# Kernel tuning notes

Measured on AMD Instinct MI355X. Metric: run time of the kernel, lower is better.

The kernel has to match this reference:

```python
"""One layer of a bidirectional hybrid retention / gated-DeltaNet diffusion backbone, run for a
context pass and a denoising step that share the same weights.

Inputs:
  x_prompt  (BATCH, SEQ, D_MODEL)          context tokens of BATCH new requests
  x_sample  (DEC_BATCH, DEC_SEQ, D_MODEL)  noisy latent tokens, flattened grid (rows = DEC_SEQ // GRID_W)
  c         (DEC_BATCH, D_MODEL)           conditioning vector of each denoising request
  state_ret (DEC_BATCH, DEPTH, 2, RET_HEADS, RET_DK, RET_DV)  cached final context retention states [fwd, bwd]
  state_dn  (DEC_BATCH, DEPTH, 2, DN_HEADS, DN_DK, DN_DV)     cached final context gated-delta states [fwd, bwd]
  c_ctx     (D_MODEL,)                     learned constant modulation vector for context tokens
  remaining arrays: per-layer weights with a leading DEPTH axis.
Returns the tuple (y_prompt, y_sample, new_state_ret, new_state_dn):
  y_prompt      (BATCH, SEQ, D_MODEL)       context stream after the last layer
  y_sample      (DEC_BATCH, DEC_SEQ, D_MODEL) latent stream after the last layer
  new_state_ret (BATCH, DEPTH, 2, RET_HEADS, RET_DK, RET_DV)  final context retention states [fwd, bwd]
  new_state_dn  (BATCH, DEPTH, 2, DN_HEADS, DN_DK, DN_DV)     final context gated-delta states [fwd, bwd]
"""
import jax
import jax.numpy as jnp
from jax import lax
import numpy as np

D_MODEL = 1024
BATCH = 16
SEQ = 256
DEPTH = 1
DEC_BATCH = 4
DEC_SEQ = 2048

GRID_W = 64
CHUNK = 64
RET_HEADS = 4
RET_DK = 128
RET_DV = 256
DN_HEADS = 4
DN_DK = 128
DN_DV = 256
CONV_WIDTH = 3
ROPE_BASE = 10000.0
EPS = 1e-6
D_FF = (((8 * D_MODEL + 2) // 3) + 255) // 256 * 256
RET_QK = RET_HEADS * RET_DK
RET_VW = RET_HEADS * RET_DV
DN_QK = DN_HEADS * DN_DK
DN_VW = DN_HEADS * DN_DV
DN_CONV_CH = 2 * DN_QK + DN_VW
IN_WIDTHS = (RET_QK, RET_QK, RET_VW, RET_VW, DN_QK, DN_QK, DN_VW, DN_VW, 2 * DN_HEADS, 2 * DN_HEADS, D_MODEL, D_MODEL)
IN_COLS = 2 * RET_QK + 2 * RET_VW + 2 * DN_QK + 2 * DN_VW + 4 * DN_HEADS + 2 * D_MODEL


def _split_cols(t, widths):
    idx, acc = [], 0
    for w in widths[:-1]:
        acc += w
        idx.append(acc)
    return jnp.split(t, idx, axis=-1)


def _rmsnorm(x, w):
    xf = x.astype(jnp.float32)
    y = xf * lax.rsqrt(jnp.mean(xf * xf, axis=-1, keepdims=True) + EPS)
    return (y * w.astype(jnp.float32)).astype(x.dtype)


def _l2norm(x):
    xf = x.astype(jnp.float32)
    return xf * lax.rsqrt(jnp.sum(xf * xf, axis=-1, keepdims=True) + EPS)


def _flip(t):
    return t[:, ::-1]


def _to_chunks(t):
    B, L = t.shape[:2]
    t = t.reshape((B, L // CHUNK, CHUNK) + t.shape[2:])
    perm = (1, 0, 3, 2) + tuple(range(4, t.ndim))
    return jnp.transpose(t, perm)


def _from_chunks(t):
    n, B, H, C, d = t.shape
    return jnp.transpose(t, (1, 0, 3, 2, 4)).reshape(B, n * C, H, d)


def _grid_rope(L):
    rows = L // GRID_W
    row_idx = jnp.repeat(jnp.arange(rows, dtype=jnp.float32), GRID_W)
    col_idx = (jnp.arange(L) % GRID_W).astype(jnp.float32)
    n_freq = RET_DK // 4
    freqs = ROPE_BASE ** (-jnp.arange(n_freq, dtype=jnp.float32) / n_freq)
    ang = jnp.concatenate([row_idx[:, None] * freqs, col_idx[:, None] * freqs], axis=-1)
    return jnp.cos(ang), jnp.sin(ang)


def _apply_rope(x, cos, sin):
    xp = x.astype(jnp.float32).reshape(x.shape[:-1] + (x.shape[-1] // 2, 2))
    x0, x1 = xp[..., 0], xp[..., 1]
    c, s = cos[None, :, None, :], sin[None, :, None, :]
    out = jnp.stack([x0 * c - x1 * s, x0 * s + x1 * c], axis=-1)
    return out.reshape(x.shape).astype(x.dtype)


def _short_conv(x, w):
    C = x.shape[-1]
    pad = CONV_WIDTH // 2
    return lax.conv_general_dilated(x, w[:, None, :].astype(x.dtype), window_strides=(1,), padding=[(pad, pad)], dimension_numbers=('NWC', 'WIO', 'NWC'), feature_group_count=C)


def _retention_chunked(q, k, v, log_gamma, s0):
    '''Chunkwise-recurrent retention, one direction.
    q, k: (B, L, H, DK); v: (B, L, H, DV); log_gamma: (H,); s0: (B, H, DK, DV).
    S_t = gamma S_{t-1} + k_t v_t^T,  o_t = q_t S_t.  Returns o (B, L, H, DV) f32, final S f32.'''
    qc, kc, vc = (_to_chunks(t.astype(jnp.float32)) for t in (q, k, v))
    pos = jnp.arange(CHUNK, dtype=jnp.float32)
    diff = pos[:, None] - pos[None, :]
    lower = diff >= 0
    lg = log_gamma.astype(jnp.float32)[:, None, None]
    intra = jnp.where(lower, jnp.exp(lg * jnp.where(lower, diff, 0.0)), 0.0)
    q_dec = jnp.exp(lg[:, :, 0] * (pos + 1.0))
    k_dec = jnp.exp(lg[:, :, 0] * (CHUNK - 1.0 - pos))
    c_dec = jnp.exp(lg[:, 0, 0] * CHUNK)

    def step(S, inp):
        qi, ki, vi = inp
        scores = jnp.einsum('bhid,bhjd->bhij', qi, ki) * intra
        o = jnp.einsum('bhij,bhjv->bhiv', scores, vi) + jnp.einsum('bhid,bhdv->bhiv', qi, S) * q_dec[..., None]
        S = S * c_dec[:, None, None] + jnp.einsum('bhjd,bhjv->bhdv', ki * k_dec[..., None], vi)
        return S, o

    S, oc = lax.scan(step, s0.astype(jnp.float32), (qc, kc, vc))
    return _from_chunks(oc), S


def _gated_delta_chunked(q, k, v, beta, log_alpha, s0):
    '''Chunked gated delta rule, one direction (WY / UT form).
    q, k: (B, L, H, DK) l2-normalised; v: (B, L, H, DV); beta, log_alpha: (B, L, H); s0: (B, H, DK, DV).
    S_t = alpha_t (I - beta_t k_t k_t^T) S_{t-1} + beta_t k_t v_t^T,  o_t = S_t^T q_t.'''
    qc, kc, vc = (_to_chunks(t.astype(jnp.float32)) for t in (q, k, v))
    bc, ac = _to_chunks(beta.astype(jnp.float32)), _to_chunks(log_alpha.astype(jnp.float32))
    tril = jnp.tril(jnp.ones((CHUNK, CHUNK), dtype=bool))
    strict = jnp.tril(jnp.ones((CHUNK, CHUNK), dtype=bool), -1)
    eye = jnp.eye(CHUNK, dtype=jnp.float32)

    def step(S, inp):
        qi, ki, vi, bi, ai = inp
        g = jnp.cumsum(ai, axis=-1)
        decay = jnp.exp(jnp.where(tril, g[..., :, None] - g[..., None, :], -jnp.inf))
        kb = ki * bi[..., None]
        a_mat = eye + jnp.where(strict, jnp.einsum('bhid,bhjd->bhij', kb, ki) * decay, 0.0)
        u = lax.linalg.triangular_solve(a_mat, vi * bi[..., None], left_side=True, lower=True, unit_diagonal=True)
        w = lax.linalg.triangular_solve(a_mat, kb * jnp.exp(g)[..., None], left_side=True, lower=True, unit_diagonal=True)
        v_new = u - jnp.einsum('bhcd,bhdv->bhcv', w, S)
        scores = jnp.einsum('bhid,bhjd->bhij', qi, ki) * decay
        o = jnp.einsum('bhcd,bhdv->bhcv', qi * jnp.exp(g)[..., None], S) + jnp.einsum('bhij,bhjv->bhiv', scores, v_new)
        g_last = g[..., -1:]
        S = S * jnp.exp(g_last)[..., None] + jnp.einsum('bhcd,bhcv->bhdv', ki * jnp.exp(g_last - g)[..., None], v_new)
        return S, o

    S, oc = lax.scan(step, s0.astype(jnp.float32), (qc, kc, vc, bc, ac))
    return _from_chunks(oc), S


def _token_mixers(h, p, s_ret0, s_dn0, rope):
    '''Parallel retention and gated-DeltaNet branches from one combined projection, gated merge.'''
    B, L, _ = h.shape
    proj = h @ p['w_in']
    r_q, r_k, r_v, r_g, d_q, d_k, d_v, d_z, d_b, d_a, g_r, g_d = _split_cols(proj, IN_WIDTHS)

    rq = r_q.reshape(B, L, RET_HEADS, RET_DK) * (RET_DK ** -0.5)
    rk = r_k.reshape(B, L, RET_HEADS, RET_DK)
    rv = r_v.reshape(B, L, RET_HEADS, RET_DV)
    if rope is not None:
        rq = _apply_rope(rq, rope[0], rope[1])
        rk = _apply_rope(rk, rope[0], rope[1])
    log_gamma = jax.nn.log_sigmoid(p['ret_decay_logit'].astype(jnp.float32))
    o_f, sr_f = _retention_chunked(rq, rk, rv, log_gamma[0], s_ret0[:, 0])
    o_b, sr_b = _retention_chunked(_flip(rq), _flip(rk), _flip(rv), log_gamma[1], s_ret0[:, 1])
    o_r = o_f + _flip(o_b)
    mu = jnp.mean(o_r, axis=-1, keepdims=True)
    var = jnp.mean(jnp.square(o_r - mu), axis=-1, keepdims=True)
    o_r = (o_r - mu) * lax.rsqrt(var + EPS) * p['ret_gn_w'].astype(jnp.float32).reshape(RET_HEADS, RET_DV)
    y_r = (jax.nn.silu(r_g) * o_r.reshape(B, L, RET_VW).astype(h.dtype)) @ p['w_ret_o']

    qkv = jax.nn.silu(_short_conv(jnp.concatenate([d_q, d_k, d_v], axis=-1), p['conv_w']))
    dq, dk, dv = _split_cols(qkv, (DN_QK, DN_QK, DN_VW))
    dq = _l2norm(dq.reshape(B, L, DN_HEADS, DN_DK)) * (DN_DK ** -0.5)
    dk = _l2norm(dk.reshape(B, L, DN_HEADS, DN_DK))
    dv = dv.reshape(B, L, DN_HEADS, DN_DV)
    beta = jax.nn.sigmoid(d_b.astype(jnp.float32)).reshape(B, L, 2, DN_HEADS)
    log_alpha = -jnp.exp(p['dn_a_log'].astype(jnp.float32)) * jax.nn.softplus(d_a.astype(jnp.float32).reshape(B, L, 2, DN_HEADS) + p['dn_dt_bias'].astype(jnp.float32))
    od_f, sd_f = _gated_delta_chunked(dq, dk, dv, beta[:, :, 0], log_alpha[:, :, 0], s_dn0[:, 0])
    od_b, sd_b = _gated_delta_chunked(_flip(dq), _flip(dk), _flip(dv), _flip(beta[:, :, 1]), _flip(log_alpha[:, :, 1]), s_dn0[:, 1])
    o_d = od_f + _flip(od_b)
    o_d = o_d * lax.rsqrt(jnp.mean(o_d * o_d, axis=-1, keepdims=True) + EPS) * p['dn_norm_w'].astype(jnp.float32)
    o_d = o_d * jax.nn.silu(d_z.astype(jnp.float32).reshape(B, L, DN_HEADS, DN_DV))
    y_d = o_d.reshape(B, L, DN_VW).astype(h.dtype) @ p['w_dn_o']

    merged = jax.nn.sigmoid(g_r) * y_r + jax.nn.sigmoid(g_d) * y_d
    out = merged @ p['w_out']
    return out, jnp.stack([sr_f, sr_b], axis=1), jnp.stack([sd_f, sd_b], axis=1)


def _layer(x, cond, s_ret0, s_dn0, rope, p):
    '''Sandwich-normed, adaLN-modulated mixer sub-layer then SwiGLU sub-layer.'''
    mod = (jax.nn.silu(cond) @ p['w_mod'] + p['b_mod'])[:, None, :]
    sh1, sc1, g1, sh2, sc2, g2 = jnp.split(mod, 6, axis=-1)
    nw = p['norm_w']
    h = _rmsnorm(x, nw[0]) * (1 + sc1) + sh1
    m, s_ret, s_dn = _token_mixers(h, p, s_ret0, s_dn0, rope)
    x = x + g1 * _rmsnorm(m, nw[1])
    h = _rmsnorm(x, nw[2]) * (1 + sc2) + sh2
    gate, up = jnp.split(h @ p['w_ffn_in'], 2, axis=-1)
    f = (jax.nn.silu(gate) * up) @ p['w_ffn_out']
    x = x + g2 * _rmsnorm(f, nw[3])
    return x, s_ret, s_dn


def setup_inputs(seed: int = 0) -> dict:
    key = jax.random.key(seed)
    ks = jax.random.split(key, 24)
    f32 = jnp.float32

    def nrm(k, shape, scale):
        return jax.random.normal(k, shape, f32) * scale

    heads_exp = 5.0 + jnp.arange(RET_HEADS, dtype=f32)
    ret_logit0 = jnp.log(jnp.exp2(heads_exp) - 1.0)
    dt = jnp.exp(jax.random.uniform(ks[12], (DEPTH, 2, DN_HEADS), f32, np.log(1e-3), np.log(1e-1)))
    return {
        'x_prompt': nrm(ks[0], (BATCH, SEQ, D_MODEL), 1.0),
        'x_sample': nrm(ks[1], (DEC_BATCH, DEC_SEQ, D_MODEL), 1.0),
        'c': nrm(ks[2], (DEC_BATCH, D_MODEL), 1.0),
        'state_ret': nrm(ks[3], (DEC_BATCH, DEPTH, 2, RET_HEADS, RET_DK, RET_DV), 0.1),
        'state_dn': nrm(ks[4], (DEC_BATCH, DEPTH, 2, DN_HEADS, DN_DK, DN_DV), 0.1),
        'c_ctx': nrm(ks[5], (D_MODEL,), 1.0),
        'w_mod': nrm(ks[6], (DEPTH, D_MODEL, 6 * D_MODEL), 0.5 * D_MODEL ** -0.5),
        'b_mod': nrm(ks[7], (DEPTH, 6 * D_MODEL), 0.02),
        'norm_w': 1.0 + nrm(ks[8], (DEPTH, 4, D_MODEL), 0.02),
        'w_in': nrm(ks[9], (DEPTH, D_MODEL, IN_COLS), D_MODEL ** -0.5),
        'conv_w': nrm(ks[10], (DEPTH, CONV_WIDTH, DN_CONV_CH), CONV_WIDTH ** -0.5),
        'ret_decay_logit': ret_logit0 + nrm(ks[11], (DEPTH, 2, RET_HEADS), 0.1),
        'ret_gn_w': 1.0 + nrm(ks[13], (DEPTH, RET_VW), 0.02),
        'dn_a_log': jnp.log(jax.random.uniform(ks[14], (DEPTH, 2, DN_HEADS), f32, 1.0, 16.0)),
        'dn_dt_bias': dt + jnp.log(-jnp.expm1(-dt)),
        'dn_norm_w': 1.0 + nrm(ks[15], (DEPTH, DN_DV), 0.02),
        'w_ret_o': nrm(ks[16], (DEPTH, RET_VW, D_MODEL), RET_VW ** -0.5),
        'w_dn_o': nrm(ks[17], (DEPTH, DN_VW, D_MODEL), DN_VW ** -0.5),
        'w_out': nrm(ks[18], (DEPTH, D_MODEL, D_MODEL), D_MODEL ** -0.5),
        'w_ffn_in': nrm(ks[19], (DEPTH, D_MODEL, 2 * D_FF), D_MODEL ** -0.5),
        'w_ffn_out': nrm(ks[20], (DEPTH, D_FF, D_MODEL), D_FF ** -0.5),
    }


def reference(x_prompt, x_sample, c, state_ret, state_dn, c_ctx, w_mod, b_mod, norm_w, w_in, conv_w, ret_decay_logit, ret_gn_w, dn_a_log, dn_dt_bias, dn_norm_w, w_ret_o, w_dn_o, w_out, w_ffn_in, w_ffn_out):
    rope = _grid_rope(x_sample.shape[1])
    ctx_cond = c_ctx[None, :]
    n_ctx = x_prompt.shape[0]
    zero_ret = jnp.zeros((n_ctx, 2, RET_HEADS, RET_DK, RET_DV), jnp.float32)
    zero_dn = jnp.zeros((n_ctx, 2, DN_HEADS, DN_DK, DN_DV), jnp.float32)
    y_prompt, y_sample = x_prompt, x_sample
    ret_states, dn_states = [], []
    for l in range(DEPTH):
        p = {'w_mod': w_mod[l], 'b_mod': b_mod[l], 'norm_w': norm_w[l], 'w_in': w_in[l], 'conv_w': conv_w[l],
             'ret_decay_logit': ret_decay_logit[l], 'ret_gn_w': ret_gn_w[l], 'dn_a_log': dn_a_log[l],
             'dn_dt_bias': dn_dt_bias[l], 'dn_norm_w': dn_norm_w[l], 'w_ret_o': w_ret_o[l], 'w_dn_o': w_dn_o[l],
             'w_out': w_out[l], 'w_ffn_in': w_ffn_in[l], 'w_ffn_out': w_ffn_out[l]}
        y_prompt, s_ret, s_dn = _layer(y_prompt, ctx_cond, zero_ret, zero_dn, None, p)
        ret_states.append(s_ret)
        dn_states.append(s_dn)
        y_sample, _, _ = _layer(y_sample, c, state_ret[:, l], state_dn[:, l], rope, p)
    new_state_ret = jnp.stack(ret_states, axis=1).astype(x_prompt.dtype)
    new_state_dn = jnp.stack(dn_states, axis=1).astype(x_prompt.dtype)
    return (y_prompt, y_sample, new_state_ret, new_state_dn)
```

## Files before the change

kernel.hip:

```cpp
#include <hip/hip_runtime.h>
#include <hip/hip_cooperative_groups.h>
#include <cstdio>
#include <cstdint>
namespace cg = cooperative_groups;

#define LAS __attribute__((address_space(3)))
typedef unsigned short bf16_t;
typedef short bf16x8 __attribute__((ext_vector_type(8)));
typedef float f32x4 __attribute__((ext_vector_type(4)));
typedef float f32x2 __attribute__((ext_vector_type(2)));
typedef unsigned u32x4 __attribute__((ext_vector_type(4)));
typedef unsigned u32x2 __attribute__((ext_vector_type(2)));

constexpr int D = 1024, MCTX = 4096, MLAT = 8192, MTOT = 12288, LCTX = 256, LLAT = 2048, NCTX = 16, NLAT = 4;
constexpr int NH = 4, DK = 128, DV = 256, DFF = 2816, INC = 8208;
constexpr float EPS = 1e-6f;
constexpr float QSCALE = 0.08838834764831845f;
constexpr int NTHREADS = 512, NWAVES = 8;
constexpr int LDS_BYTES = 135168;
constexpr int Q_RQ = 0, Q_RK = 512, Q_RV = 1024, Q_DQ = 2048, Q_DK = 2560, Q_DV = 3072, LDQ = 4096;
constexpr int G_RG = 0, G_DZ = 1024, G_GR = 2048, G_GD = 3072, LDG = 4096;
constexpr int C_RQ = 0, C_RG = 2048, C_DQ = 3072, C_DZ = 5120, C_DB = 6144, C_GR = 6160;

constexpr size_t MiB = 1u << 20;
constexpr size_t WS_MOD = 0;
constexpr size_t WS_ROPE = 128 * 1024;
constexpr size_t WS_BAR = 1152 * 1024;
constexpr size_t WS_BA = 1280 * 1024;
constexpr size_t WS_WQKV = 2 * MiB;
constexpr size_t WS_WGATE = 10 * MiB;
constexpr size_t WS_WRO = 18 * MiB, WS_WDO = 20 * MiB, WS_WOUT = 22 * MiB;
constexpr size_t WS_H = 24 * MiB;
constexpr size_t WS_QKV = 48 * MiB;
constexpr size_t WS_MATS_DN = 144 * MiB;
constexpr size_t WS_MATS_RT = 170 * MiB;
constexpr size_t WS_KB = 182 * MiB;
constexpr size_t WS_HALO = 194 * MiB;
constexpr size_t WS_O = 196 * MiB;
constexpr size_t WS_F1 = 8 * MiB;
constexpr size_t WS_END = 255 * MiB;
constexpr size_t WS_AR = 144 * MiB, WS_AD = 168 * MiB, WS_MERGED = 144 * MiB;
constexpr size_t WS_WF1 = 244 * MiB, WS_WF2 = 2 * MiB;

struct Params {
  const float* in[21];
  float* out;
  unsigned char* ws;
};
enum { I_XP = 0, I_XS, I_C, I_SRET, I_SDN, I_CCTX, I_WMOD, I_BMOD, I_NORMW, I_WIN, I_CONVW, I_DECAY, I_GNW, I_ALOG, I_DTB, I_DNW, I_WRO, I_WDO, I_WOUT, I_WF1, I_WF2 };

__device__ __forceinline__ float bf2f(unsigned short b) { return __uint_as_float((unsigned)b << 16); }
__device__ __forceinline__ unsigned f2bf(float f) { unsigned u = __float_as_uint(f); return (u + 0x7fffu + ((u >> 16) & 1u)) >> 16; }
typedef __bf16 bfx2_t __attribute__((ext_vector_type(2)));
__device__ __forceinline__ unsigned pk2(float lo, float hi) { const f32x2 t = {lo, hi}; return __builtin_bit_cast(unsigned, __builtin_convertvector(t, bfx2_t)); }
__device__ __forceinline__ unsigned cvt_pk_bf16(float lo, float hi) { return pk2(lo, hi); }

__device__ __forceinline__ float lo_bf(unsigned w) { return __uint_as_float(w << 16); }
__device__ __forceinline__ float hi_bf(unsigned w) { return __uint_as_float(w & 0xffff0000u); }
__device__ __forceinline__ float siluf(float x) { return x * __builtin_amdgcn_rcpf(1.f + __expf(-x)); }
__device__ __forceinline__ float sigmf(float x) { return __builtin_amdgcn_rcpf(1.f + __expf(-x)); }
__device__ __forceinline__ float softplusf(float x) { return x > 20.f ? x : log1pf(expf(x)); }
__device__ __forceinline__ float wave_sum(float v) {
#pragma unroll
  for (int o = 1; o < 64; o <<= 1) v += __shfl_xor(v, o);
  return v;
}
__device__ __forceinline__ int lane_id() { return (int)__builtin_amdgcn_mbcnt_hi(~0u, __builtin_amdgcn_mbcnt_lo(~0u, 0u)); }
__device__ __forceinline__ int cond_of_row(int m) { return m < MCTX ? 0 : 1 + (m - MCTX) / LLAT; }
__device__ __forceinline__ const float* xrow(const Params& p, int m) { return m < MCTX ? p.in[I_XP] + (size_t)m * D : p.in[I_XS] + (size_t)(m - MCTX) * D; }


__device__ __forceinline__ int lane_id();
#define XB_TMO      128
#define XB_XCNT(j)  (256  + 64 * (j))
#define XB_XSUB(j)  (1280 + 64 * (j))
#define XB_XGEN(j)  (2304 + 64 * (j))
#define XB_TOP      3328
#define XB_TOPGEN   3392
#define XCD_BAR_WORDS 3456
#define XB_SPIN_CAP (1u << 18)
__device__ __forceinline__ unsigned xb_ld(unsigned* p)              { return __hip_atomic_load(p, __ATOMIC_RELAXED, __HIP_MEMORY_SCOPE_AGENT); }
__device__ __forceinline__ unsigned xb_add(unsigned* p, unsigned v) { return __hip_atomic_fetch_add(p, v, __ATOMIC_RELAXED, __HIP_MEMORY_SCOPE_AGENT); }
__device__ __forceinline__ unsigned xb_xcc_id() { return (unsigned)__builtin_amdgcn_s_getreg((3 << 11) | 20) & 0xFu; }
#define XB_SPIN(cond, bar) do { unsigned _sp = 0; while (cond) { __builtin_amdgcn_s_sleep(1); \
    if ((++_sp & 255u) == 0u) { if (xb_ld(&(bar)[XB_TMO])) break; if (_sp > XB_SPIN_CAP) { atomicAdd(&(bar)[XB_TMO], 1u); break; } } } } while (0)
struct XcdBarrier { unsigned* bar; unsigned x; volatile LAS unsigned* st; };
__device__ __forceinline__ XcdBarrier xcd_barrier_post(unsigned* bar, volatile LAS unsigned* st) {
  XcdBarrier b; b.bar = bar; b.x = xb_xcc_id(); b.st = st;
  if (threadIdx.x == 0) (void)xb_add(&bar[XB_XCNT(b.x)], 1u);
  return b;
}
__device__ __forceinline__ void xcd_barrier_complete(unsigned* bar, unsigned x, unsigned& nloc, unsigned& nx) {
  const unsigned G = gridDim.x * gridDim.y * gridDim.z;
  unsigned sum, cnt, mine, sp = 0u;
  for (;;) {
    sum = 0u; cnt = 0u; mine = 0u;
#pragma unroll
    for (unsigned j = 0; j < 16; ++j) { const unsigned c = xb_ld(&bar[XB_XCNT(j)]); sum += c; cnt += (c > 0u) ? 1u : 0u; mine = (j == x) ? c : mine; }
    if (sum == G) break;
    __builtin_amdgcn_s_sleep(1);
    if ((++sp & 255u) == 0u) { if (xb_ld(&bar[XB_TMO])) break; if (sp > XB_SPIN_CAP) { atomicAdd(&bar[XB_TMO], 1u); break; } }
  }
  nloc = mine > 0u ? mine : 1u; nx = cnt > 0u ? cnt : 1u;
}
__device__ __forceinline__ void xcd_barrier(const XcdBarrier& b, const int wave) {
  asm volatile("s_waitcnt vmcnt(0)" ::: "memory");
  __syncthreads();
  if (wave == 0 && lane_id() == 0) {
    unsigned* bar = b.bar;
    __builtin_amdgcn_s_waitcnt(0);
    unsigned nloc = b.st[0], nx = b.st[1];
    if (nloc == 0u) { xcd_barrier_complete(bar, b.x, nloc, nx); b.st[0] = nloc; b.st[1] = nx; }
    const unsigned old = xb_add(&bar[XB_XSUB(b.x)], 1u);
    const unsigned gen = old / nloc;
    if (old + 1u == (gen + 1u) * nloc) {
      __builtin_amdgcn_fence(__ATOMIC_RELEASE, "agent");
      asm volatile("s_waitcnt vmcnt(0)" ::: "memory");
      const unsigned og = xb_add(&bar[XB_TOP], 1u);
      const unsigned tg = og / nx;
      if (og + 1u == (tg + 1u) * nx) xb_add(&bar[XB_TOPGEN], 1u);
      else XB_SPIN(xb_ld(&bar[XB_TOPGEN]) == tg, bar);
      __builtin_amdgcn_fence(__ATOMIC_ACQUIRE, "agent");
      xb_add(&bar[XB_XGEN(b.x)], 1u);
      asm volatile("s_waitcnt vmcnt(0)" ::: "memory");
    } else {
      XB_SPIN(xb_ld(&bar[XB_XGEN(b.x)]) == gen, bar);
      __builtin_amdgcn_fence(__ATOMIC_ACQUIRE, "agent");
      asm volatile("s_waitcnt vmcnt(0)" ::: "memory");
    }
  }
  __syncthreads();
}

namespace pg8 {
constexpr int BM = 256, BK = 64, HALF = 128, HTB = HALF * BK * 2, STAGE_BYTES = 8 * HTB, NXCD = 8, WGM = 8;
__host__ __device__ __forceinline__ int lds_byte(int r, int c) { const int st = (r >> 4) * 2 + (c >> 5), rr = r & 15, cc = c & 31, ob = rr * 64 + cc * 2; return st * 1024 + (ob ^ (((ob >> 9) & 1) << 5)); }
__host__ __device__ __forceinline__ void stage_rc(int b, int& R, int& C) { const int st = b / 1024, sb = b % 1024, swz = sb ^ (((sb >> 9) & 1) << 5); R = (st >> 1) * 16 + swz / 64; C = (st & 1) * 32 + (swz % 64) / 2; }
__host__ __device__ __forceinline__ int perm32(int rho) { const int n = rho >> 4, i = rho & 15; return 8 * (i >> 2) + 4 * n + (i & 3); }
struct Unit { int pm, pn; };
struct Gemm { const bf16_t* A; const bf16_t* Bt; int M, N, K; int ld; };
struct OneUnit {
  int pm, pn;
  __device__ __forceinline__ bool next(int i, Unit& u) const { if (i != 0) return false; u.pm = pm; u.pn = pn; return true; }
  __device__ __forceinline__ void a_ready(const Unit&) const {}
  __device__ __forceinline__ void done(const Unit&) const {}
};
struct StaticOrder {
  int nM, nN, nwg, G, c;
  __host__ __device__ void init(int M, int N, int G_, int c_) { nM = M / BM; nN = N / BM; nwg = nM * nN; G = G_; c = c_; }
  __host__ __device__ bool next(int i, Unit& u) const {
    const long L = (long)i * G + c; if (L >= nwg) return false;
    int wgid = (int)L; { const int q = nwg / NXCD, r = nwg % NXCD, xcd = wgid % NXCD, off = wgid / NXCD; wgid = (xcd < r ? xcd * (q + 1) : r * (q + 1) + (xcd - r) * q) + off; }
    const int nig = WGM * nN, gid = wgid / nig, fm = gid * WGM, gsz = (nM - fm) < WGM ? (nM - fm) : WGM;
    u.pm = fm + ((wgid % nig) % gsz); u.pn = (wgid % nig) / gsz; return true;
  }
  __device__ __forceinline__ void a_ready(const Unit&) const {}
  __device__ __forceinline__ void done(const Unit&) const {}
};

template <int MODE  > struct EpiBf16Act {
  static constexpr bool PERM = true, AFTER_DRAIN = false;
  bf16_t* O; int ldc;
  __device__ __forceinline__ void operator()(const f32x4 (&acc)[2][2][4][2], const Unit& u, int wr, int wc, int fr, int fq) const {
    const int row0 = u.pm * BM + wr * 64 + fr, col0 = u.pn * BM + wc * 32 + 8 * fq;
    const bool sg = u.pn >= 8;
#pragma unroll
    for (int ai = 0; ai < 2; ++ai)
#pragma unroll
      for (int m = 0; m < 4; ++m) { bf16_t* rowp = O + (size_t)(row0 + ai * HALF + m * 16) * ldc + col0;
#pragma unroll
        for (int bj = 0; bj < 2; ++bj) { f32x4 v0 = acc[ai][bj][m][0], v1 = acc[ai][bj][m][1];
          if (MODE == 1) {
#pragma unroll
            for (int i = 0; i < 4; ++i) { const float s0 = __builtin_amdgcn_rcpf(1.f + __expf(-v0[i])), s1 = __builtin_amdgcn_rcpf(1.f + __expf(-v1[i]));
              v0[i] = sg ? s0 : v0[i] * s0; v1[i] = sg ? s1 : v1[i] * s1; } }
          u32x4 w; w.x = cvt_pk_bf16(v0[0], v0[1]); w.y = cvt_pk_bf16(v0[2], v0[3]); w.z = cvt_pk_bf16(v1[0], v1[1]); w.w = cvt_pk_bf16(v1[2], v1[3]);
          *(u32x4*)(rowp + bj * HALF) = w; } }
  }
};
struct EpiQKV {
  static constexpr bool PERM = true, AFTER_DRAIN = false;
  bf16_t* O; int ldc; bf16_t* HALO;
  __device__ __forceinline__ void operator()(const f32x4 (&acc)[2][2][4][2], const Unit& u, int wr, int wc, int fr, int fq) const {
    const int row0 = u.pm * BM + wr * 64 + fr, col0 = u.pn * BM + wc * 32 + 8 * fq;
#pragma unroll
    for (int ai = 0; ai < 2; ++ai)
#pragma unroll
      for (int m = 0; m < 4; ++m) { const int row = row0 + ai * HALF + m * 16; bf16_t* rowp = O + (size_t)row * ldc + col0;
#pragma unroll
        for (int bj = 0; bj < 2; ++bj) { const f32x4 v0 = acc[ai][bj][m][0], v1 = acc[ai][bj][m][1];
          u32x4 w; w.x = cvt_pk_bf16(v0[0], v0[1]); w.y = cvt_pk_bf16(v0[2], v0[3]); w.z = cvt_pk_bf16(v1[0], v1[1]); w.w = cvt_pk_bf16(v1[2], v1[3]);
          *(u32x4*)(rowp + bj * HALF) = w;
          if (u.pn >= 8 && ((m == 0 && fr == 0) || (m == 3 && fr == 15)))
            *(u32x4*)(HALO + ((size_t)(row >> 6) * 2 + (m == 3 ? 1 : 0)) * 2048 + (col0 - 2048) + bj * HALF) = w; } }
  }
};
struct EpiGateMul {
  static constexpr bool PERM = true, AFTER_DRAIN = false;
  bf16_t* O; int ldc; const bf16_t* G; int ldg; const bf16_t* Add;
  __device__ __forceinline__ void operator()(const f32x4 (&acc)[2][2][4][2], const Unit& u, int wr, int wc, int fr, int fq) const {
    const int row0 = u.pm * BM + wr * 64 + fr, col0 = u.pn * BM + wc * 32 + 8 * fq;
#pragma unroll
    for (int ai = 0; ai < 2; ++ai)
#pragma unroll
      for (int m = 0; m < 4; ++m) { const size_t r = (size_t)(row0 + ai * HALF + m * 16);
#pragma unroll
        for (int bj = 0; bj < 2; ++bj) { const f32x4 v0 = acc[ai][bj][m][0], v1 = acc[ai][bj][m][1];
          const u32x4 g = *(const u32x4*)(G + r * ldg + col0 + bj * HALF);
          float o[8] = {v0[0] * lo_bf(g.x), v0[1] * hi_bf(g.x), v0[2] * lo_bf(g.y), v0[3] * hi_bf(g.y), v1[0] * lo_bf(g.z), v1[1] * hi_bf(g.z), v1[2] * lo_bf(g.w), v1[3] * hi_bf(g.w)};
          if (Add) { const u32x4 a = *(const u32x4*)(Add + r * ldc + col0 + bj * HALF);
            o[0] += lo_bf(a.x); o[1] += hi_bf(a.x); o[2] += lo_bf(a.y); o[3] += hi_bf(a.y); o[4] += lo_bf(a.z); o[5] += hi_bf(a.z); o[6] += lo_bf(a.w); o[7] += hi_bf(a.w); }
          u32x4 w; w.x = cvt_pk_bf16(o[0], o[1]); w.y = cvt_pk_bf16(o[2], o[3]); w.z = cvt_pk_bf16(o[4], o[5]); w.w = cvt_pk_bf16(o[6], o[7]);
          *(u32x4*)(O + r * ldc + col0 + bj * HALF) = w; } }
  }
};
struct EpiF32 {
  static constexpr bool PERM = false, AFTER_DRAIN = false;
  float* O; int ldc;
  __device__ __forceinline__ void operator()(const f32x4 (&acc)[2][2][4][2], const Unit& u, int wr, int wc, int fr, int fq) const {
    const int row0 = u.pm * BM + wr * 64 + fr, col0 = u.pn * BM + wc * 32 + 4 * fq;
#pragma unroll
    for (int ai = 0; ai < 2; ++ai)
#pragma unroll
      for (int m = 0; m < 4; ++m) { float* rowp = O + (size_t)(row0 + ai * HALF + m * 16) * ldc + col0;
#pragma unroll
        for (int bj = 0; bj < 2; ++bj)
#pragma unroll
          for (int n = 0; n < 2; ++n) *(f32x4*)(rowp + bj * HALF + n * 16) = acc[ai][bj][m][n]; }
  }
};
struct EpiSwiGLU {
  static constexpr bool PERM = true, AFTER_DRAIN = false;
  bf16_t* O; int ldc;
  __device__ __forceinline__ void operator()(const f32x4 (&acc)[2][2][4][2], const Unit& u, int wr, int wc, int fr, int fq) const {
    const int row0 = u.pm * BM + wr * 64 + fr, col0 = u.pn * HALF + wc * 32 + 8 * fq;
#pragma unroll
    for (int ai = 0; ai < 2; ++ai)
#pragma unroll
      for (int m = 0; m < 4; ++m) { bf16_t* rowp = O + (size_t)(row0 + ai * HALF + m * 16) * ldc + col0;
        float o[8];
#pragma unroll
        for (int n = 0; n < 2; ++n)
#pragma unroll
          for (int i = 0; i < 4; ++i) { const float g = acc[ai][0][m][n][i], up = acc[ai][1][m][n][i]; o[4 * n + i] = g * __builtin_amdgcn_rcpf(1.f + __expf(-g)) * up; }
        u32x4 w; w.x = cvt_pk_bf16(o[0], o[1]); w.y = cvt_pk_bf16(o[2], o[3]); w.z = cvt_pk_bf16(o[4], o[5]); w.w = cvt_pk_bf16(o[6], o[7]);
        *(u32x4*)rowp = w; }
  }
};

template <class Epi, class Sched, bool ALIGN_EPI = false, bool SP2 = false>
__device__ __forceinline__ void gemm_phase(LAS unsigned char* lds, const Gemm g, const Sched& S, const Epi& E, const int wid) {
  int lane_o = lane_id(); asm volatile("" : "+v"(lane_o));
  const int lane = lane_o, tid = (wid << 6) | lane, wr = wid >> 2, wc = wid & 3, fr = lane & 15, fq = lane >> 4;
  const int K = g.ld ? g.ld : g.K, nt = g.K / BK;
  unsigned voffA[2], voffB[2];
#pragma unroll
  for (int i = 0; i < 2; ++i) { int R, C; stage_rc(tid * 16 + i * 8192, R, C); const int Rb = Epi::PERM ? ((R & ~31) + perm32(R & 31)) : R;
    voffA[i] = (unsigned)(R * K + C) * 2u; voffB[i] = (unsigned)(Rb * K + C) * 2u; }
  const size_t kstep = (size_t)(BK * 2);
  const size_t hstep = (size_t)HALF * K * 2;
  const size_t tstep = 2 * hstep;
  const unsigned ldsw = (unsigned)wid * 1024u;
  const int aoff = lds_byte(wr * 64 + fr, fq * 8), boff = lds_byte(wc * 32 + fr, fq * 8);
#define PG8_SA(b, h) (((b) * 2 + (h)) * HTB)
#define PG8_SB(b, h) ((4 + (b) * 2 + (h)) * HTB)
#define PG8_STAGE(bufoff, gbase, voff) do { _Pragma("unroll") for (int _i = 0; _i < 2; ++_i) \
    __builtin_amdgcn_global_load_lds((const unsigned*)((const char*)(gbase) + (voff)[_i]), (LAS unsigned*)(lds + (bufoff) + ldsw + _i * 8192), 16, 0, 0); } while (0)
#define PG8_LDA(dst, b, h) do { _Pragma("unroll") for (int m = 0; m < 4; ++m) _Pragma("unroll") for (int k = 0; k < 2; ++k) dst[m][k] = *(const LAS bf16x8*)(lds + PG8_SA(b, h) + aoff + m * 2048 + k * 1024); } while (0)
#define PG8_LDB(dst, b, h) do { _Pragma("unroll") for (int n = 0; n < 2; ++n) _Pragma("unroll") for (int k = 0; k < 2; ++k) dst[n][k] = *(const LAS bf16x8*)(lds + PG8_SB(b, h) + boff + n * 2048 + k * 1024); } while (0)
#define PG8_MMA(ai, bj, At, Bt) do { __builtin_amdgcn_s_setprio(1); _Pragma("unroll") for (int m = 0; m < 4; ++m) _Pragma("unroll") for (int n = 0; n < 2; ++n) _Pragma("unroll") for (int k = 0; k < 2; ++k) \
    acc[ai][bj][m][n] = __builtin_amdgcn_mfma_f32_16x16x32_bf16(Bt[n][k], At[m][k], acc[ai][bj][m][n], 0, 0, 0); __builtin_amdgcn_s_setprio(0); } while (0)
#define PG8_WAIT_V(n) asm volatile("s_waitcnt vmcnt(" #n ")" ::: "memory")
#define PG8_WAIT_L(n) asm volatile("s_waitcnt lgkmcnt(" #n ")" ::: "memory")
#define PG8_BAR __builtin_amdgcn_s_barrier()
#define PG8_SCHED __builtin_amdgcn_sched_barrier(0)
  Unit cur, nxt; int ui = 0;
  if (!S.next(0, cur)) return;
  f32x4 acc[2][2][4][2];
#pragma unroll
  for (int a = 0; a < 2; ++a)
#pragma unroll
    for (int b = 0; b < 2; ++b)
#pragma unroll
      for (int m = 0; m < 4; ++m)
#pragma unroll
        for (int n = 0; n < 2; ++n) acc[a][b][m][n] = (f32x4){0.f, 0.f, 0.f, 0.f};
  bf16x8 At[4][2], B0[2][2], B1[2][2];
  const char* cA = (const char*)g.A + (size_t)cur.pm * tstep; const char* cB = (const char*)g.Bt + (size_t)cur.pn * tstep;
  S.a_ready(cur);
  if constexpr (SP2) {
    PG8_STAGE(PG8_SB(0, 0), cB, voffB); PG8_STAGE(PG8_SB(0, 1), cB + hstep, voffB); PG8_STAGE(PG8_SA(0, 0), cA, voffA); PG8_STAGE(PG8_SA(0, 1), cA + hstep, voffA);
    if (wr == 1) PG8_BAR;
    PG8_WAIT_V(2); PG8_BAR;
    PG8_STAGE(PG8_SB(1, 0), cB + kstep, voffB); PG8_STAGE(PG8_SA(1, 0), cA + kstep, voffA); PG8_STAGE(PG8_SB(1, 1), cB + hstep + kstep, voffB);
    PG8_WAIT_V(6); PG8_BAR;
  } else {
    PG8_STAGE(PG8_SB(0, 0), cB, voffB); PG8_STAGE(PG8_SA(0, 0), cA, voffA); PG8_STAGE(PG8_SB(0, 1), cB + hstep, voffB); PG8_STAGE(PG8_SA(0, 1), cA + hstep, voffA);
    if (wr == 1) PG8_BAR;
    PG8_WAIT_V(4); PG8_BAR;
    PG8_STAGE(PG8_SB(1, 0), cB + kstep, voffB); PG8_STAGE(PG8_SA(1, 0), cA + kstep, voffA); PG8_STAGE(PG8_SB(1, 1), cB + hstep + kstep, voffB);
    PG8_WAIT_V(6); PG8_BAR;
  }
  for (;;) {
    const bool has_next = S.next(ui + 1, nxt);
    const char* nA = has_next ? (const char*)g.A + (size_t)nxt.pm * tstep : cA; const char* nB = has_next ? (const char*)g.Bt + (size_t)nxt.pn * tstep : cB;
    for (int t = 0; t < nt; t += 2) {
      const bool last = (t == nt - 2);
      const char* a1 = cA + (size_t)(t + 1) * kstep;
      const char* a2 = last ? nA : cA + (size_t)(t + 2) * kstep; const char* b2 = last ? nB : cB + (size_t)(t + 2) * kstep;
      const char* a3 = a2 + kstep; const char* b3 = b2 + kstep;
      if (last && has_next) S.a_ready(nxt);
      if constexpr (SP2) {
        PG8_LDB(B0, 0, 0); PG8_LDB(B1, 0, 1); PG8_SCHED; PG8_LDA(At, 0, 0); PG8_STAGE(PG8_SA(1, 1), a1 + hstep, voffA);
        PG8_WAIT_V(8); PG8_WAIT_L(0); PG8_BAR; PG8_MMA(0, 0, At, B0); PG8_MMA(0, 1, At, B1); PG8_BAR; PG8_SCHED;
        PG8_LDA(At, 0, 1); PG8_STAGE(PG8_SB(0, 0), b2, voffB); PG8_STAGE(PG8_SB(0, 1), b2 + hstep, voffB); PG8_STAGE(PG8_SA(0, 0), a2, voffA);
        PG8_WAIT_V(8); PG8_WAIT_L(0); PG8_BAR; PG8_MMA(1, 0, At, B0); PG8_MMA(1, 1, At, B1); PG8_BAR; PG8_SCHED;
        PG8_LDB(B0, 1, 0); PG8_LDB(B1, 1, 1); PG8_SCHED; PG8_LDA(At, 1, 0); PG8_STAGE(PG8_SA(0, 1), a2 + hstep, voffA);
        PG8_WAIT_V(8); PG8_WAIT_L(0); PG8_BAR; PG8_MMA(0, 0, At, B0); PG8_MMA(0, 1, At, B1); PG8_BAR; PG8_SCHED;
        PG8_LDA(At, 1, 1); PG8_STAGE(PG8_SB(1, 0), b3, voffB); PG8_STAGE(PG8_SB(1, 1), b3 + hstep, voffB); PG8_STAGE(PG8_SA(1, 0), a3, voffA);
        PG8_WAIT_V(8); PG8_WAIT_L(0); PG8_BAR; PG8_MMA(1, 0, At, B0); PG8_MMA(1, 1, At, B1); PG8_BAR; PG8_SCHED;
      } else {
        PG8_LDB(B0, 0, 0); PG8_SCHED; PG8_LDA(At, 0, 0); PG8_STAGE(PG8_SA(1, 1), a1 + hstep, voffA);
        PG8_WAIT_L(8); PG8_BAR; PG8_WAIT_L(0); PG8_MMA(0, 0, At, B0); PG8_BAR; PG8_SCHED;
        PG8_LDB(B1, 0, 1); PG8_STAGE(PG8_SB(0, 0), b2, voffB);
        PG8_BAR; PG8_WAIT_L(0); PG8_MMA(0, 1, At, B1); PG8_BAR;
        PG8_LDA(At, 0, 1); PG8_STAGE(PG8_SA(0, 0), a2, voffA);
        PG8_BAR; PG8_WAIT_L(0); PG8_MMA(1, 0, At, B0); PG8_BAR; PG8_SCHED;
        PG8_STAGE(PG8_SB(0, 1), b2 + hstep, voffB);
        PG8_WAIT_V(6); PG8_BAR; PG8_MMA(1, 1, At, B1); PG8_BAR;
        PG8_LDB(B0, 1, 0); PG8_SCHED; PG8_LDA(At, 1, 0); PG8_STAGE(PG8_SA(0, 1), a2 + hstep, voffA);
        PG8_WAIT_L(8); PG8_BAR; PG8_WAIT_L(0); PG8_MMA(0, 0, At, B0); PG8_BAR; PG8_SCHED;
        PG8_LDB(B1, 1, 1); PG8_STAGE(PG8_SB(1, 0), b3, voffB);
        PG8_BAR; PG8_WAIT_L(0); PG8_MMA(0, 1, At, B1); PG8_BAR;
        PG8_LDA(At, 1, 1); PG8_STAGE(PG8_SA(1, 0), a3, voffA);
        PG8_BAR; PG8_WAIT_L(0); PG8_MMA(1, 0, At, B0); PG8_BAR; PG8_SCHED;
        PG8_STAGE(PG8_SB(1, 1), b3 + hstep, voffB);
        PG8_WAIT_V(6); PG8_BAR; PG8_MMA(1, 1, At, B1); PG8_BAR;
      }
    }
    if constexpr (ALIGN_EPI) { if (wr == 0) PG8_BAR; }
    if constexpr (!Epi::AFTER_DRAIN) { E(acc, cur, wr, wc, fr, fq); S.done(cur); }
    if (!has_next) break;
#pragma unroll
    for (int a = 0; a < 2; ++a)
#pragma unroll
      for (int b = 0; b < 2; ++b)
#pragma unroll
        for (int m = 0; m < 4; ++m)
#pragma unroll
          for (int n = 0; n < 2; ++n) acc[a][b][m][n] = (f32x4){0.f, 0.f, 0.f, 0.f};
    cur = nxt; cA = nA; cB = nB; ++ui;
    if constexpr (ALIGN_EPI) { if (wr == 1) PG8_BAR; }
  }
  PG8_WAIT_V(0);
  if constexpr (!ALIGN_EPI) { if (wr == 0) PG8_BAR; }
  PG8_BAR;
#undef PG8_SA
#undef PG8_SB
#undef PG8_STAGE
#undef PG8_LDA
#undef PG8_LDB
#undef PG8_MMA
#undef PG8_WAIT_V
#undef PG8_WAIT_L
#undef PG8_BAR
#undef PG8_SCHED
}
}

typedef float f32x16 __attribute__((ext_vector_type(16)));
typedef float f32x8 __attribute__((ext_vector_type(8)));
typedef short s16x4 __attribute__((ext_vector_type(4)));
typedef __bf16 bfx8 __attribute__((ext_vector_type(8)));
#define MFMA32(a, b, c) __builtin_amdgcn_mfma_f32_32x32x16_bf16((a), (b), (c), 0, 0, 0)
__device__ __forceinline__ bf16x8 cvt8(f32x8 t) { return __builtin_bit_cast(bf16x8, __builtin_convertvector(t, bfx8)); }
__device__ __forceinline__ bf16x8 pack8(const f32x16& x, int s) {
  const f32x8 t = {x[8 * s], x[8 * s + 1], x[8 * s + 2], x[8 * s + 3], x[8 * s + 4], x[8 * s + 5], x[8 * s + 6], x[8 * s + 7]};
  return cvt8(t);
}
__device__ __forceinline__ f32x16 zero16() { f32x16 z; for (int i = 0; i < 16; ++i) z[i] = 0.f; return z; }
__device__ __forceinline__ unsigned off_b(unsigned row, unsigned ch) { return 256u * row + 16u * (ch ^ (((row & 3u) << 2) | ((row >> 2) & 3u))); }
__device__ __forceinline__ int swap12(int p) { return ((p & 1) << 1) | (p >> 1); }
__device__ __forceinline__ bf16x8 lds_rd128(LAS unsigned char* lds, unsigned off) { return *(const LAS bf16x8*)(lds + off); }
__device__ __forceinline__ bf16x8 lds_tr2(LAS unsigned char* lds, unsigned off_lo, unsigned off_hi) {
  const s16x4 lo = __builtin_amdgcn_ds_read_tr16_b64_v4i16((LAS s16x4*)(lds + off_lo));
  const s16x4 hi = __builtin_amdgcn_ds_read_tr16_b64_v4i16((LAS s16x4*)(lds + off_hi));
  return __builtin_shufflevector(lo, hi, 0, 1, 2, 3, 4, 5, 6, 7);
}
__device__ __forceinline__ void glds16(const void* g, LAS unsigned char* l) {
  unsigned keep; const unsigned dst = __builtin_amdgcn_readfirstlane((unsigned)(size_t)l);
  asm volatile("s_mov_b32 %0, m0\n\ts_mov_b32 m0, %2\n\ts_nop 0\n\tglobal_load_lds_dwordx4 %1, off\n\ts_mov_b32 m0, %0" : "=&s"(keep) : "v"(g), "s"(dst) : "memory");
}
__device__ __forceinline__ unsigned rowfrag_off(int lane, int mt, int ks) { return off_b(32 * mt + (lane & 31), 2 * ks + (lane >> 5)); }
__device__ __forceinline__ unsigned vtr_off(int lane, int cb, int ks, int sec) {
  const int g = lane >> 4, i = lane & 15, hh = g >> 1, half16 = g & 1, qq = i >> 2, p = i & 3;
  const int row = 16 * ks + 4 * hh + 8 * sec + qq, col = cb + 16 * half16 + 4 * p;
  return off_b(row, col >> 3) + (col & 7) * 2;
}
__device__ __forceinline__ unsigned ktr_off(int lane, int mt, int ks, int sec) {
  const int g = lane >> 4, i = lane & 15, hh = g >> 1, half16 = g & 1, qq = i >> 2, p = i & 3;
  const int row = 16 * ks + 4 * hh + 8 * sec + qq, col = 32 * mt + 16 * half16 + 4 * swap12(p);
  return off_b(row, col >> 3) + (col & 7) * 2;
}
__device__ __forceinline__ int crow(int reg, int h) { return (reg & 3) + 8 * (reg >> 2) + 4 * h; }
__device__ __forceinline__ int srow(int reg, int h) { return 16 * (reg >> 3) + 8 * h + 4 * ((reg >> 2) & 1) + (reg & 3); }
__device__ __forceinline__ void rowscale(f32x16& a, const LAS float* vec, int h, float sgn) {
#pragma unroll
  for (int g4 = 0; g4 < 4; ++g4) { const f32x4 s = *(const LAS f32x4*)(vec + 8 * g4 + 4 * h);
    a[4 * g4] *= s.x * sgn; a[4 * g4 + 1] *= s.y * sgn; a[4 * g4 + 2] *= s.z * sgn; a[4 * g4 + 3] *= s.w * sgn; }
}
__device__ __forceinline__ void stage_img_piece(const unsigned char* src, size_t pitch, LAS unsigned char* img, int pc, int lane) {
  const unsigned row = 4 * pc + (lane >> 4), chp = lane & 15, ch = chp ^ (((row & 3u) << 2) | ((row >> 2) & 3u));
  glds16(src + (size_t)row * pitch + ch * 16, img + 1024 * pc);
}
constexpr int SC_BUF = 66560, SC_Q = 0, SC_K = 16384, SC_M = 32768, SC_V = 50176, SC_VEC = 2 * SC_BUF;
constexpr int DN_BLOB = 17408, RT_BLOB = 8192;
__device__ __forceinline__ void glds16_s(const unsigned char* base_uniform, unsigned voff, LAS unsigned char* l) {
  unsigned keep; const unsigned dst = __builtin_amdgcn_readfirstlane((unsigned)(size_t)l);
  const unsigned long long b = (unsigned long long)(size_t)base_uniform;
  const unsigned long long bs = ((unsigned long long)(unsigned)__builtin_amdgcn_readfirstlane((unsigned)(b >> 32)) << 32) | (unsigned)__builtin_amdgcn_readfirstlane((unsigned)b);
  asm volatile("s_mov_b32 %0, m0\n\ts_mov_b32 m0, %3\n\ts_nop 0\n\tglobal_load_lds_dwordx4 %1, %2\n\ts_mov_b32 m0, %0" : "=&s"(keep) : "v"(voff), "s"(bs), "s"(dst) : "memory");
}
struct StageOff { unsigned q[2], k[2], m; };
__device__ __forceinline__ StageOff scan_stage_offsets(int w, int lane, unsigned kpitch) {
  StageOff o;
#pragma unroll
  for (int i = 0; i < 2; ++i) { const unsigned pc = w + 8 * i, row = 4 * pc + (lane >> 4), chp = lane & 15, ch = chp ^ (((row & 3u) << 2) | ((row >> 2) & 3u));
    o.q[i] = row * (unsigned)(LDQ * 2) + ch * 16; o.k[i] = row * kpitch + ch * 16; }
  o.m = lane * 16;
  return o;
}
__device__ __forceinline__ void scan_stage(LAS unsigned char* lds, int buf, int type, int dir, int h, int gc, const bf16_t* QKV, const bf16_t* KBUF,
                                           const unsigned char* MATS_RT, const unsigned char* MATS_DN, int half, int w, const StageOff& so) {
  const size_t row0 = (size_t)gc * 64;
  const unsigned char* rowp = (const unsigned char*)(QKV + row0 * LDQ);
  const unsigned char* qsrc = rowp + (type ? Q_DQ + h * DK : Q_RQ + h * DK) * 2;
  const unsigned char* ksrc = rowp + (type ? Q_DK + h * DK : Q_RK + h * DK) * 2;
  if (!type && dir) ksrc = (const unsigned char*)(KBUF + row0 * 512 + h * DK);
  const unsigned char* vsrc = rowp + (type ? Q_DV + h * DV : Q_RV + h * DV) * 2 + half * 256;
  LAS unsigned char* B = lds + buf * SC_BUF;
#pragma unroll
  for (int i = 0; i < 2; ++i) { const int pc = w + 8 * i;
    glds16_s(qsrc, so.q[i], B + SC_Q + 1024 * pc); glds16_s(ksrc, so.k[i], B + SC_K + 1024 * pc); glds16_s(vsrc, so.q[i], B + SC_V + 1024 * pc); }
  const unsigned char* blob = type ? MATS_DN + (size_t)((gc * 4 + h) * 2 + dir) * DN_BLOB : MATS_RT + (size_t)((gc * 4 + h) * 2 + dir) * RT_BLOB;
  const int np = type ? 17 : 8;
  for (int pc = w; pc < np; pc += 8) glds16_s(blob + pc * 1024, so.m, B + SC_M + pc * 1024);
}

__device__ __forceinline__ void transpose_item(const float* W, int ldw, int K, int src_col0, bf16_t* WT, int dst_row0, int k0, LAS float* scr, int lane) {
#pragma unroll 8
  for (int i = 0; i < 32; ++i) { const int kk = 2 * i + (lane >> 5); scr[kk * 33 + (lane & 31)] = W[(size_t)(k0 + kk) * ldw + src_col0 + (lane & 31)]; }
  asm volatile("s_waitcnt lgkmcnt(0)" ::: "memory");
  const int c = lane & 7;
#pragma unroll
  for (int j = 0; j < 4; ++j) { const int n = (lane >> 3) + 8 * j; const LAS float* s = scr + (8 * c) * 33 + n;
    u32x4 o; o.x = pk2(s[0 * 33], s[1 * 33]); o.y = pk2(s[2 * 33], s[3 * 33]); o.z = pk2(s[4 * 33], s[5 * 33]); o.w = pk2(s[6 * 33], s[7 * 33]);
    *(u32x4*)(WT + (size_t)(dst_row0 + n) * K + k0 + 8 * c) = o; }
  asm volatile("s_waitcnt lgkmcnt(0)" ::: "memory");
}

template <class ColMap> __device__ __forceinline__ void transpose_matrix(const float* W, int ldw, int K, int N, bf16_t* WT, ColMap cm, LAS float* scr, int gw, int ngw, int lane) {
  const int nblk = N / 32, items = (K / 64) * nblk;
  for (int it = gw; it < items; it += ngw) { const int kb = it / nblk, nb = it % nblk; transpose_item(W, ldw, K, cm(32 * nb), WT, 32 * nb, 64 * kb, scr, lane); }
}


__device__ __forceinline__ void late_weight_conversions(const Params& p, bf16_t* WGATE, bf16_t* WRO, bf16_t* WDO, bf16_t* WOUT, bf16_t* WF1, bf16_t* WF2, LAS float* scr, int gw2, int ngw2, int lane) {
  transpose_matrix(p.in[I_WIN], INC, D, 4096, WGATE, [](int n) { return n < 1024 ? C_RG + n : (n < 2048 ? C_DZ + (n - 1024) : C_GR + (n - 2048)); }, scr, gw2, ngw2, lane);
  transpose_matrix(p.in[I_WRO], D, D, D, WRO, [](int n) { return n; }, scr, gw2, ngw2, lane);
  transpose_matrix(p.in[I_WDO], D, D, D, WDO, [](int n) { return n; }, scr, gw2, ngw2, lane);
  transpose_matrix(p.in[I_WOUT], D, D, D, WOUT, [](int n) { return n; }, scr, gw2, ngw2, lane);
  transpose_matrix(p.in[I_WF1], 2 * DFF, D, 2 * DFF, WF1, [](int n) { const int pn = n >> 8, w = n & 255; return w < 128 ? 128 * pn + w : DFF + 128 * pn + (w - 128); }, scr, gw2, ngw2, lane);
  transpose_matrix(p.in[I_WF2], D, DFF, D, WF2, [](int n) { return n; }, scr, gw2, ngw2, lane);
}

__global__ void __launch_bounds__(NTHREADS) fwd_megakernel(Params p) {
  extern __shared__ __attribute__((aligned(16))) unsigned char lds_raw[];
  LAS unsigned char* lds = (LAS unsigned char*)lds_raw;
  cg::grid_group grid = cg::this_grid();
  volatile LAS unsigned* bar_st = (volatile LAS unsigned*)(lds + LDS_BYTES - 64);
  if (threadIdx.x < 2) bar_st[threadIdx.x] = 0u;
  __syncthreads();
  const XcdBarrier xbar = xcd_barrier_post((unsigned*)(p.ws + WS_BAR), bar_st);
  if (p.ws == nullptr) grid.sync();
#define GRID_BARRIER() xcd_barrier(xbar, wave)
  const int wave = __builtin_amdgcn_readfirstlane(threadIdx.x >> 6);
#define PHASE_TID() int lane_p = lane_id(); asm volatile("" : "+v"(lane_p)); const int lane = lane_p, tid = (wave << 6) | lane; (void)tid;
  const int G = gridDim.x, bid = blockIdx.x;
  const int gw = bid * NWAVES + wave, ngw = G * NWAVES;
  unsigned char* ws = p.ws;
  float* MOD = (float*)(ws + WS_MOD);
  f32x2* ROPE = (f32x2*)(ws + WS_ROPE);
  float* BA = (float*)(ws + WS_BA);
  float* DECLG = (float*)(ws + WS_MOD + 122880);
  bf16_t* WQKV = (bf16_t*)(ws + WS_WQKV); bf16_t* WGATE = (bf16_t*)(ws + WS_WGATE);
  bf16_t* WRO = (bf16_t*)(ws + WS_WRO); bf16_t* WDO = (bf16_t*)(ws + WS_WDO); bf16_t* WOUT = (bf16_t*)(ws + WS_WOUT);
  bf16_t* HB = (bf16_t*)(ws + WS_H);
  bf16_t* QKV = (bf16_t*)(ws + WS_QKV);
  bf16_t* KBUF = (bf16_t*)(ws + WS_KB); bf16_t* HALO = (bf16_t*)(ws + WS_HALO);
  unsigned char* MATS_RT = ws + WS_MATS_RT; unsigned char* MATS_DN = ws + WS_MATS_DN;
  unsigned char* LSCR = ws + WS_O; constexpr int LSCR_STRIDE = 16896;
  bf16_t* ODF = (bf16_t*)(ws + WS_O); bf16_t* ODB = ODF + (size_t)MTOT * D;
  bf16_t* ORF = (bf16_t*)p.out; bf16_t* ORB = ORF + (size_t)MTOT * D;
  float* NS_RET = p.out + (size_t)MTOT * D; float* NS_DN = NS_RET + (size_t)NCTX * 2 * NH * DK * DV;

  {
    PHASE_TID();
    LAS float* scr = (LAS float*)(lds + wave * 16384);
    transpose_matrix(p.in[I_WIN], INC, D, 4096, WQKV, [](int n) { return n < 2048 ? n : n + 1024; }, scr, gw, ngw, lane);
    const bool LATE_CONV = G > 128;
    bf16_t* WF1 = (bf16_t*)(ws + WS_WF1); bf16_t* WF2 = (bf16_t*)(ws + WS_WF2);
    if (!LATE_CONV) late_weight_conversions(p, WGATE, WRO, WDO, WOUT, WF1, WF2, scr, gw, ngw, lane);
    {
      __syncthreads();
      LAS float* scond = (LAS float*)lds;
      LAS float* red = scond + 5 * D;
      for (int i = tid; i < 5 * D; i += NTHREADS) { const int c = i >> 10, k = i & 1023; scond[i] = siluf(c == 0 ? p.in[I_CCTX][k] : p.in[I_C][(c - 1) * D + k]); }
      __syncthreads();
      for (int it = bid; it < 6 * D / 32; it += G) {
        const int col = it * 32 + (lane & 31), rpar = lane >> 5;
        float acc[5] = {0.f, 0.f, 0.f, 0.f, 0.f};
        const float* wm = p.in[I_WMOD] + (size_t)(128 * wave + rpar) * 6 * D + col;
#pragma unroll 16
        for (int i = 0; i < 64; ++i) { const float wv = wm[(size_t)(2 * i) * 6 * D]; const int k = 128 * wave + 2 * i + rpar;
#pragma unroll
          for (int c = 0; c < 5; ++c) acc[c] += scond[c * D + k] * wv; }
#pragma unroll
        for (int c = 0; c < 5; ++c) { acc[c] += __shfl_xor(acc[c], 32); if (lane < 32) red[(wave * 5 + c) * 32 + lane] = acc[c]; }
        __syncthreads();
        if (tid < 160) { const int c = tid >> 5, n = tid & 31; float s = 0.f;
#pragma unroll
          for (int ww = 0; ww < 8; ++ww) s += red[(ww * 5 + c) * 32 + n];
          MOD[c * 6 * D + it * 32 + n] = s + p.in[I_BMOD][it * 32 + n]; }
        __syncthreads();
      }
    }
    for (int i = bid * NTHREADS + tid; i < LLAT * 64; i += G * NTHREADS) { const int l = i >> 6, pr = i & 63;
      const float freq = powf(10000.f, -(float)(pr & 31) / 32.f); const float ang = (pr < 32 ? (float)(l >> 6) : (float)(l & 63)) * freq;
      ROPE[i] = (f32x2){cosf(ang), sinf(ang)}; }
    if (bid == 0 && tid < 8) DECLG[tid] = -softplusf(-p.in[I_DECAY][tid]);
  }
  GRID_BARRIER();

  {
    PHASE_TID();
    LAS float* wba = (LAS float*)lds;
    for (int i = tid; i < D * 16; i += NTHREADS) wba[(i & 15) * 1028 + (i >> 4)] = p.in[I_WIN][(size_t)(i >> 4) * INC + C_DB + (i & 15)];
    __syncthreads();
    const float* nw = p.in[I_NORMW];
    const float neg_ea = -expf(p.in[I_ALOG][(lane >> 2) & 7]), dtb = p.in[I_DTB][(lane >> 2) & 7];
    f32x4 xn[4];
    if (gw < MTOT) { const float* xr0 = xrow(p, gw);
#pragma unroll
      for (int j = 0; j < 4; ++j) xn[j] = *(const f32x4*)(xr0 + 4 * lane + 256 * j); }
    for (int m = gw; m < MTOT; m += ngw) {
      const float* md = MOD + (size_t)cond_of_row(m) * 6 * D;
      f32x4 x4[4], w4[4], sc4[4], sh4[4]; float s = 0.f;
#pragma unroll
      for (int j = 0; j < 4; ++j) x4[j] = xn[j];
#pragma unroll
      for (int j = 0; j < 4; ++j) { const int c0 = 4 * lane + 256 * j; w4[j] = *(const f32x4*)(nw + c0); sc4[j] = *(const f32x4*)(md + D + c0); sh4[j] = *(const f32x4*)(md + c0); }
      __builtin_amdgcn_sched_barrier(0);
      { const int mn = m + ngw < MTOT ? m + ngw : m; const float* xr1 = xrow(p, mn);
#pragma unroll
        for (int j = 0; j < 4; ++j) xn[j] = *(const f32x4*)(xr1 + 4 * lane + 256 * j); }
      __builtin_amdgcn_sched_barrier(0);
#pragma unroll
      for (int j = 0; j < 4; ++j) s += (x4[j].x * x4[j].x + x4[j].y * x4[j].y) + (x4[j].z * x4[j].z + x4[j].w * x4[j].w);
      const float r = rsqrtf(wave_sum(s) * (1.f / D) + EPS);
      float dots[16];
#pragma unroll
      for (int n = 0; n < 16; ++n) dots[n] = 0.f;
#pragma unroll
      for (int j = 0; j < 4; ++j) { const int c0 = 4 * lane + 256 * j;
        const f32x4 h = x4[j] * r * w4[j] * (sc4[j] + 1.f) + sh4[j];
        u32x2 o; o.x = pk2(h.x, h.y); o.y = pk2(h.z, h.w);
        *(u32x2*)(HB + (size_t)m * D + c0) = o;
#pragma unroll
        for (int n = 0; n < 16; ++n) { const f32x4 wv = *(const LAS f32x4*)(wba + n * 1028 + c0); dots[n] += (h.x * wv.x + h.y * wv.y) + (h.z * wv.z + h.w * wv.w); }
        __builtin_amdgcn_sched_barrier(0);
      }
#pragma unroll
      for (int i = 0; i < 8; ++i) { const bool up = lane & 32; const float snd = up ? dots[i] : dots[i + 8], kp = up ? dots[i + 8] : dots[i]; dots[i] = kp + __shfl_xor(snd, 32); }
#pragma unroll
      for (int i = 0; i < 4; ++i) { const bool up = lane & 16; const float snd = up ? dots[i] : dots[i + 4], kp = up ? dots[i + 4] : dots[i]; dots[i] = kp + __shfl_xor(snd, 16); }
#pragma unroll
      for (int i = 0; i < 2; ++i) { const bool up = lane & 8; const float snd = up ? dots[i] : dots[i + 2], kp = up ? dots[i + 2] : dots[i]; dots[i] = kp + __shfl_xor(snd, 8); }
      { const bool up = lane & 4; const float snd = up ? dots[0] : dots[1], kp = up ? dots[1] : dots[0]; dots[0] = kp + __shfl_xor(snd, 4); }
      dots[0] += __shfl_xor(dots[0], 2); dots[0] += __shfl_xor(dots[0], 1);
      if ((lane & 3) == 0) { const int n = lane >> 2; const float d = dots[0];
        BA[(size_t)m * 16 + n] = n < 8 ? sigmf(d) : neg_ea * softplusf(d + dtb); }
    }
  }
  GRID_BARRIER();

  {
    pg8::Gemm g{HB, WQKV, MTOT, 4096, D}; pg8::StaticOrder S; S.init(MTOT, 4096, G, bid);
    pg8::EpiQKV E{QKV, LDQ, HALO};
    pg8::gemm_phase<pg8::EpiQKV, pg8::StaticOrder, true, true>(lds, g, S, E, wave);
  }
  GRID_BARRIER();

  {
    PHASE_TID();
    constexpr int PI_RQ = 0, PI_RK = 16384, PI_DQ = 32768, PI_DK = 49152;
    constexpr int PM_QKR = 65536, PM_QKD = PM_QKR + 17408, PM_KKD = PM_QKD + 17408;
    constexpr int PV = PM_KKD + 17408;
    constexpr int PL_F = 0, PL_B = 17408, PT_F = 34816, PT_B = 52224;
    const int w = wave;
    const float* cw = p.in[I_CONVW];
    u32x4 qraw[2], kraw[2], rawa[2][2][3], rawb[4][3]; float ba4[4] = {0.f, 0.f, 0.f, 0.f};
#define P2_LOADS(ITEM, TID) do { const int gc_ = (ITEM) >> 2, h_ = (ITEM) & 3, row0_ = gc_ * 64; const bool lat_ = row0_ >= MCTX; \
      const int L_ = lat_ ? LLAT : LCTX, t0_ = lat_ ? ((row0_ - MCTX) & (LLAT - 1)) : (row0_ & (LCTX - 1)); \
      const size_t s1m_ = (size_t)row0_ + ((TID) >> 3); \
      _Pragma("unroll") for (int c = 0; c < 2; ++c) { const int ch = ((TID) & 7) * 2 + c; \
        qraw[c] = *(const u32x4*)(QKV + s1m_ * LDQ + Q_RQ + h_ * DK + ch * 8); kraw[c] = *(const u32x4*)(QKV + s1m_ * LDQ + Q_RK + h_ * DK + ch * 8); } \
      _Pragma("unroll") for (int ps = 0; ps < 2; ++ps) _Pragma("unroll") for (int wh = 0; wh < 2; ++wh) _Pragma("unroll") for (int wd = 0; wd < 3; ++wd) { \
          const int row = ((TID) >> 4) + 32 * ps, rr = row + wd - 1, t = t0_ + rr; const int dch = wh * 512 + h_ * DK + ((TID) & 15) * 8; \
          u32x4 x = (u32x4){0u, 0u, 0u, 0u}; \
          if (t >= 0 && t < L_) { \
            if (rr < 0) x = *(const u32x4*)(HALO + ((size_t)(gc_ - 1) * 2 + 1) * 2048 + dch); \
            else if (rr > 63) x = *(const u32x4*)(HALO + ((size_t)(gc_ + 1) * 2 + 0) * 2048 + dch); \
            else x = *(const u32x4*)(QKV + (size_t)(row0_ + rr) * LDQ + Q_DQ + dch); } \
          rawa[ps][wh][wd] = x; } \
      _Pragma("unroll") for (int n = 0; n < 4; ++n) _Pragma("unroll") for (int wd = 0; wd < 3; ++wd) { \
          const int idx = (TID) + 512 * n, row = idx >> 5, ch = idx & 31, rr = row + wd - 1, t = t0_ + rr; const int dch = 1024 + h_ * DV + ch * 8; \
          u32x4 x = (u32x4){0u, 0u, 0u, 0u}; \
          if (t >= 0 && t < L_) { \
            if (rr < 0) x = *(const u32x4*)(HALO + ((size_t)(gc_ - 1) * 2 + 1) * 2048 + dch); \
            else if (rr > 63) x = *(const u32x4*)(HALO + ((size_t)(gc_ + 1) * 2 + 0) * 2048 + dch); \
            else x = *(const u32x4*)(QKV + (size_t)(row0_ + rr) * LDQ + Q_DQ + dch); } \
          rawb[n][wd] = x; } \
      if ((TID) < 64) { const float* ba = BA + (size_t)(row0_ + (TID)) * 16; ba4[0] = ba[h_]; ba4[1] = ba[4 + h_]; ba4[2] = ba[8 + h_]; ba4[3] = ba[12 + h_]; } } while (0)
    if (bid < 768) { int lane_q = lane_id(); asm volatile("" : "+v"(lane_q)); const int tid_q = (wave << 6) | lane_q; P2_LOADS(bid, tid_q); }
    for (int item = bid; item < 768; item += G) {
      int lane_o = lane_id(); asm volatile("" : "+v"(lane_o));
      const int lane = lane_o, tid = (wave << 6) | lane, r32 = lane & 31, hl = lane >> 5;
      const int gc = item >> 2, h = item & 3, row0 = gc * 64; const bool lat = row0 >= MCTX;
      const int t0 = lat ? ((row0 - MCTX) & (LLAT - 1)) : (row0 & (LCTX - 1));
      const float lgf = DECLG[h], lgb = DECLG[4 + h];
      const int s1row = tid >> 3; const size_t s1m = (size_t)row0 + s1row;
      const int ach = tid & 15;
      asm volatile("s_waitcnt vmcnt(0)" ::: "memory");
      __syncthreads();
      const float ba_bf = ba4[0], ba_bb = ba4[1], ba_af = ba4[2], ba_ab = ba4[3];
      {
        const int row = s1row; const size_t m = s1m;
        const float kfs = __expf(lgf * (float)(63 - row)), kbs = __expf(lgb * (float)row);
#pragma unroll
        for (int c = 0; c < 2; ++c) { const int ch = (tid & 7) * 2 + c;
          bf16_t* qp = QKV + m * LDQ + Q_RQ + h * DK + ch * 8; bf16_t* kp = QKV + m * LDQ + Q_RK + h * DK + ch * 8;
          const u32x4 qw = qraw[c], kw = kraw[c];
          float q[8] = {lo_bf(qw.x), hi_bf(qw.x), lo_bf(qw.y), hi_bf(qw.y), lo_bf(qw.z), hi_bf(qw.z), lo_bf(qw.w), hi_bf(qw.w)};
          float k[8] = {lo_bf(kw.x), hi_bf(kw.x), lo_bf(kw.y), hi_bf(kw.y), lo_bf(kw.z), hi_bf(kw.z), lo_bf(kw.w), hi_bf(kw.w)};
#pragma unroll
          for (int e = 0; e < 8; ++e) q[e] *= QSCALE;
          if (lat) {
#pragma unroll
            for (int e = 0; e < 4; ++e) { const f32x2 cs = ROPE[(t0 + row) * 64 + ch * 4 + e];
              const float a = q[2 * e] * cs.x - q[2 * e + 1] * cs.y, b = q[2 * e] * cs.y + q[2 * e + 1] * cs.x; q[2 * e] = a; q[2 * e + 1] = b;
              const float c2 = k[2 * e] * cs.x - k[2 * e + 1] * cs.y, d2 = k[2 * e] * cs.y + k[2 * e + 1] * cs.x; k[2 * e] = c2; k[2 * e + 1] = d2; }
          }
          u32x4 o; o.x = pk2(q[0], q[1]); o.y = pk2(q[2], q[3]); o.z = pk2(q[4], q[5]); o.w = pk2(q[6], q[7]);
          *(u32x4*)qp = o; *(LAS u32x4*)(lds + PI_RQ + off_b(row, ch)) = o;
          o.x = pk2(k[0], k[1]); o.y = pk2(k[2], k[3]); o.z = pk2(k[4], k[5]); o.w = pk2(k[6], k[7]);
          *(LAS u32x4*)(lds + PI_RK + off_b(row, ch)) = o;
          o.x = pk2(k[0] * kfs, k[1] * kfs); o.y = pk2(k[2] * kfs, k[3] * kfs); o.z = pk2(k[4] * kfs, k[5] * kfs); o.w = pk2(k[6] * kfs, k[7] * kfs);
          *(u32x4*)kp = o;
          o.x = pk2(k[0] * kbs, k[1] * kbs); o.y = pk2(k[2] * kbs, k[3] * kbs); o.z = pk2(k[4] * kbs, k[5] * kbs); o.w = pk2(k[6] * kbs, k[7] * kbs);
          *(u32x4*)(KBUF + m * 512 + h * DK + ch * 8) = o;
        }
      }
      {
        const int ch = ach;
#pragma unroll
        for (int ps = 0; ps < 2; ++ps)
#pragma unroll
          for (int wh = 0; wh < 2; ++wh) { const int row = (tid >> 4) + 32 * ps; const int dch = wh * 512 + h * DK + ch * 8;
            float a[8] = {0.f, 0.f, 0.f, 0.f, 0.f, 0.f, 0.f, 0.f};
#pragma unroll
            for (int wd = 0; wd < 3; ++wd) { const u32x4 x = rawa[ps][wh][wd]; const f32x4 w0 = *(const f32x4*)(cw + wd * 2048 + dch), w1 = *(const f32x4*)(cw + wd * 2048 + dch + 4);
              a[0] += lo_bf(x.x) * w0.x; a[1] += hi_bf(x.x) * w0.y; a[2] += lo_bf(x.y) * w0.z; a[3] += hi_bf(x.y) * w0.w;
              a[4] += lo_bf(x.z) * w1.x; a[5] += hi_bf(x.z) * w1.y; a[6] += lo_bf(x.w) * w1.z; a[7] += hi_bf(x.w) * w1.w; }
            float ss = 0.f;
#pragma unroll
            for (int e = 0; e < 8; ++e) { a[e] = siluf(a[e]); ss += a[e] * a[e]; }
            ss += __shfl_xor(ss, 1); ss += __shfl_xor(ss, 2); ss += __shfl_xor(ss, 4); ss += __shfl_xor(ss, 8);
            const float sc = rsqrtf(ss + EPS) * (wh == 0 ? QSCALE : 1.f);
            u32x4 o; o.x = pk2(a[0] * sc, a[1] * sc); o.y = pk2(a[2] * sc, a[3] * sc); o.z = pk2(a[4] * sc, a[5] * sc); o.w = pk2(a[6] * sc, a[7] * sc);
            *(u32x4*)(QKV + (size_t)(row0 + row) * LDQ + Q_DQ + dch) = o;
            *(LAS u32x4*)(lds + (wh ? PI_DK : PI_DQ) + off_b(row, ch)) = o; }
      }
      {
#pragma unroll
        for (int n = 0; n < 4; ++n) { const int idx = tid + 512 * n, row = idx >> 5, ch = idx & 31; const int dch = 1024 + h * DV + ch * 8;
          float a[8] = {0.f, 0.f, 0.f, 0.f, 0.f, 0.f, 0.f, 0.f};
#pragma unroll
          for (int wd = 0; wd < 3; ++wd) { const u32x4 x = rawb[n][wd]; const f32x4 w0 = *(const f32x4*)(cw + wd * 2048 + dch), w1 = *(const f32x4*)(cw + wd * 2048 + dch + 4);
            a[0] += lo_bf(x.x) * w0.x; a[1] += hi_bf(x.x) * w0.y; a[2] += lo_bf(x.y) * w0.z; a[3] += hi_bf(x.y) * w0.w;
            a[4] += lo_bf(x.z) * w1.x; a[5] += hi_bf(x.z) * w1.y; a[6] += lo_bf(x.w) * w1.z; a[7] += hi_bf(x.w) * w1.w; }
          u32x4 o; o.x = pk2(siluf(a[0]), siluf(a[1])); o.y = pk2(siluf(a[2]), siluf(a[3])); o.z = pk2(siluf(a[4]), siluf(a[5])); o.w = pk2(siluf(a[6]), siluf(a[7]));
          *(u32x4*)(QKV + (size_t)(row0 + row) * LDQ + Q_DQ + dch) = o; }
      }
      if (item + G < 768) P2_LOADS(item + G, tid);
      __syncthreads();
      {
        const int mi = (w >> 1) & 1, nj = w & 1;
        if (w < 4) {
          f32x16 a1 = zero16(), a2 = zero16();
#pragma unroll 2
          for (int ks = 0; ks < 8; ++ks) { a1 = MFMA32(lds_rd128(lds + PI_RQ, rowfrag_off(lane, mi, ks)), lds_rd128(lds + PI_RK, rowfrag_off(lane, nj, ks)), a1);
            a2 = MFMA32(lds_rd128(lds + PI_DQ, rowfrag_off(lane, mi, ks)), lds_rd128(lds + PI_DK, rowfrag_off(lane, nj, ks)), a2); }
          LAS float* m1 = (LAS float*)(lds + PM_QKR); LAS float* m2 = (LAS float*)(lds + PM_QKD);
#pragma unroll
          for (int reg = 0; reg < 16; ++reg) { const int o = (32 * mi + crow(reg, hl)) * 68 + 32 * nj + r32; m1[o] = a1[reg]; m2[o] = a2[reg]; }
        } else {
          f32x16 a1 = zero16();
#pragma unroll 2
          for (int ks = 0; ks < 8; ++ks) a1 = MFMA32(lds_rd128(lds + PI_DK, rowfrag_off(lane, mi, ks)), lds_rd128(lds + PI_DK, rowfrag_off(lane, nj, ks)), a1);
          LAS float* m1 = (LAS float*)(lds + PM_KKD);
#pragma unroll
          for (int reg = 0; reg < 16; ++reg) m1[(32 * mi + crow(reg, hl)) * 68 + 32 * nj + r32] = a1[reg];
        }
      }
      LAS float* vecs = (LAS float*)(lds + PV);
      if (tid < 64) {
        const float bf = ba_bf, bb = ba_bb, af = ba_af, ab = ba_ab;
        float xf = af, xb = ab;
#pragma unroll
        for (int o = 1; o < 64; o <<= 1) { const float yf = __shfl_up(xf, o), yb = __shfl_up(xb, o); if (lane >= o) { xf += yf; xb += yb; } }
        const float totf = __shfl(xf, 63), totb = __shfl(xb, 63);
        vecs[tid] = bf; vecs[64 + tid] = bb; vecs[128 + tid] = xf; vecs[192 + tid] = totb - xb + ab;
        if (tid == 0) { vecs[256] = totf; vecs[257] = totb; }
      }
      __syncthreads();
      unsigned char* blob_rt = MATS_RT + (size_t)((gc * 4 + h) * 2) * RT_BLOB; unsigned char* blob_dn = MATS_DN + (size_t)((gc * 4 + h) * 2) * DN_BLOB;
      const int lp = tid & 63, fi = tid >> 6, fmt = fi >> 2, fks = fi & 3, frow = 32 * fmt + (lp & 31), fhq = lp >> 5;
      {
        const LAS float* m1 = (const LAS float*)(lds + PM_QKR); const LAS float* m2 = (const LAS float*)(lds + PM_QKD);
        const float gfi = vecs[128 + frow], gbi = vecs[192 + frow];
        f32x8 pf, pb, df, db;
#pragma unroll
        for (int jj = 0; jj < 8; ++jj) { const int j = 16 * fks + 8 * (jj >> 2) + 4 * fhq + (jj & 3);
          const float x = m1[frow * 68 + j], y = m2[frow * 68 + j];
          pf[jj] = j <= frow ? x * __expf(lgf * (float)(frow - j)) : 0.f; pb[jj] = j >= frow ? x * __expf(lgb * (float)(j - frow)) : 0.f;
          df[jj] = j <= frow ? y * __expf(gfi - vecs[128 + j]) : 0.f; db[jj] = j >= frow ? y * __expf(gbi - vecs[192 + j]) : 0.f; }
        *(bf16x8*)(blob_rt + (fi * 64 + lp) * 16) = cvt8(pf); *(bf16x8*)(blob_rt + RT_BLOB + (fi * 64 + lp) * 16) = cvt8(pb);
        *(bf16x8*)(blob_dn + 8192 + (fi * 64 + lp) * 16) = cvt8(df); *(bf16x8*)(blob_dn + DN_BLOB + 8192 + (fi * 64 + lp) * 16) = cvt8(db);
        const LAS float* m3 = (const LAS float*)(lds + PM_KKD);
        float* lf = (float*)(LSCR + (size_t)((gc * 4 + h) * 2) * LSCR_STRIDE); float* lb = (float*)(LSCR + (size_t)((gc * 4 + h) * 2 + 1) * LSCR_STRIDE);
#pragma unroll
        for (int n = 0; n < 8; ++n) { const int e = tid + 512 * n, i = e >> 6, j = e & 63; const float kk = m3[i * 68 + j];
          lf[e] = j < i ? vecs[i] * kk * __expf(vecs[128 + i] - vecs[128 + j]) : 0.f;
          lb[e] = j > i ? vecs[64 + i] * kk * __expf(vecs[192 + i] - vecs[192 + j]) : 0.f; }
        if (tid < 64) { lf[4096 + tid] = vecs[tid]; lb[4096 + tid] = vecs[64 + tid]; }
        if (tid < 64) { const float gf = vecs[128 + tid], gb = vecs[192 + tid], glf = vecs[256], glb = vecs[257];
          float* vf = (float*)(blob_dn + 16384); float* vb = (float*)(blob_dn + DN_BLOB + 16384);
          vf[tid] = __expf(gf); vf[64 + tid] = __expf(glf - gf); vb[tid] = __expf(gb); vb[64 + tid] = __expf(glb - gb);
          if (tid == 0) { vf[128] = __expf(glf); vb[128] = __expf(glb); } }
      }
    }
  }
  asm volatile("s_waitcnt vmcnt(0)" ::: "memory");
  __syncthreads();

  {
    PHASE_TID();
    LAS unsigned short* tl = (LAS unsigned short*)(lds + wave * 16384);
    for (int sv = wave; bid + G * (sv >> 1) < 768; sv += NWAVES) {
      const int it = 2 * (bid + G * (sv >> 1)) + (sv & 1);
      int lane_o = lane_id(); asm volatile("" : "+v"(lane_o));
      const int ln = lane_o; const bool flip = it & 1; const int cl = flip ? 63 - ln : ln;
      const float* Lm = (const float*)(LSCR + (size_t)it * LSCR_STRIDE);
      float T[64], Lr[64];
#pragma unroll
      for (int i = 0; i < 64; ++i) Lr[i] = Lm[(flip ? 63 - i : i) * 64 + cl];
      const float bc = Lm[4096 + cl];
      __builtin_amdgcn_sched_barrier(0);
#pragma unroll
      for (int i = 0; i < 64; ++i) {
        const float lrow = Lr[i];
        float t0 = (ln == i) ? 1.f : 0.f, t1 = 0.f;
#pragma unroll
        for (int j = 0; j < i; ++j) { const float lj = __int_as_float(__builtin_amdgcn_readlane(__float_as_int(lrow), j)); if (j & 1) t1 -= lj * T[j]; else t0 -= lj * T[j]; }
        T[i] = t0 + t1;
        __builtin_amdgcn_sched_barrier(0);
      }
#pragma unroll
      for (int i = 0; i < 64; ++i) tl[(flip ? 63 - i : i) * 72 + cl] = (unsigned short)f2bf(T[i] * bc);
      asm volatile("s_waitcnt lgkmcnt(0)" ::: "memory");
      unsigned char* blob = MATS_DN + (size_t)it * DN_BLOB;
      const int frow = ln & 31, fhq = ln >> 5;
#pragma unroll
      for (int f = 0; f < 8; ++f) { const int mt = f >> 2, ks = f & 3;
        const LAS unsigned short* rp = tl + (32 * mt + frow) * 72 + 16 * ks + 4 * fhq;
        const u32x2 lo = *(const LAS u32x2*)rp, hi = *(const LAS u32x2*)(rp + 8);
        *(u32x4*)(blob + (f * 64 + ln) * 16) = (u32x4){lo.x, lo.y, hi.x, hi.y}; }
      asm volatile("s_waitcnt lgkmcnt(0)" ::: "memory");
    }
  }
  GRID_BARRIER();

  {
    PHASE_TID();
    const int w = wave, cb = (w & 3) * 32; const bool act = w < 4;
    LAS float* qdec = (LAS float*)(lds + SC_VEC);
    const int stride = bid < 128 ? 1000000 : (G - 128);
    for (int item = bid; item < 640; item += stride) {
      const int ci = item >> 1, half = item & 1;
      int lane_c = lane_id(); asm volatile("" : "+v"(lane_c));
      const int lane = lane_c, tid = (wave << 6) | lane, r32 = lane & 31, hl = lane >> 5;
      int type, sq, h, dir, chunk0, nsteps; bool lat;
      if (ci < 64) { lat = true; type = ci >> 5; sq = (ci >> 3) & 3; h = (ci >> 1) & 3; dir = ci & 1; chunk0 = 64 + 32 * sq; nsteps = 32; }
      else { const int c = ci - 64; lat = false; type = c >> 7; sq = (c >> 3) & 15; h = (c >> 1) & 3; dir = c & 1; chunk0 = 4 * sq; nsteps = 4; }
      f32x16 S[4];
      {
        const float* s0 = (type ? p.in[I_SDN] : p.in[I_SRET]) + ((((size_t)sq * 2 + dir) * NH + h) * DK) * DV + 128 * half + cb + r32;
        if (lat) {
#pragma unroll
          for (int mt = 0; mt < 4; ++mt)
#pragma unroll
            for (int reg = 0; reg < 16; ++reg) S[mt][reg] = s0[(size_t)(32 * mt + srow(reg, hl)) * DV];
        } else {
#pragma unroll
          for (int mt = 0; mt < 4; ++mt) S[mt] = zero16();
        }
      }
      const float lg = DECLG[dir * 4 + h];
      const float c64 = __expf(64.f * lg);
      __syncthreads();
      if (tid < 64) qdec[tid] = __expf(lg * (dir ? (float)(64 - tid) : (float)(tid + 1)));
      const StageOff soff = scan_stage_offsets(w, lane, (!type && dir) ? 1024u : (unsigned)(LDQ * 2));
      scan_stage(lds, 0, type, dir, h, chunk0 + (dir ? nsteps - 1 : 0), QKV, KBUF, MATS_RT, MATS_DN, half, w, soff);
      bf16_t* O = type ? (dir ? ODB : ODF) : (dir ? ORB : ORF);
      for (int s = 0; s < nsteps; ++s) {
        int ln = lane; asm volatile("" : "+v"(ln));
        const int r32s = ln & 31, hls = ln >> 5;
        const int buf = s & 1, gc = chunk0 + (dir ? nsteps - 1 - s : s);
        asm volatile("s_waitcnt vmcnt(0)" ::: "memory");
        __syncthreads();
        if (s + 1 < nsteps) scan_stage(lds, buf ^ 1, type, dir, h, chunk0 + (dir ? nsteps - 2 - s : s + 1), QKV, KBUF, MATS_RT, MATS_DN, half, w, soff);
        if (!act) continue;
        LAS unsigned char* B = lds + buf * SC_BUF;
        bf16_t* ob = O + (size_t)gc * 64 * D + h * DV + 128 * half + cb + r32s;
#define SB_ do { __builtin_amdgcn_sched_barrier(0); asm volatile("" : "+v"(ln)); } while (0)
#define STORE_O(acc) do { _Pragma("unroll") for (int mt_ = 0; mt_ < 2; ++mt_) _Pragma("unroll") for (int s2_ = 0; s2_ < 2; ++s2_) { const bf16x8 pk_ = pack8(acc[mt_], s2_); \
                          _Pragma("unroll") for (int j_ = 0; j_ < 8; ++j_) ob[(size_t)(32 * mt_ + crow(8 * s2_ + j_, ln >> 5)) * D] = (bf16_t)pk_[j_]; } } while (0)
#define LOAD_BV() do { _Pragma("unroll") for (int ks_ = 0; ks_ < 4; ++ks_) Bv[ks_] = lds_tr2(B + SC_V, vtr_off(ln, cb, ks_, 0), vtr_off(ln, cb, ks_, 1)); } while (0)
#define ROWS_AB(acc, IMG) do { bf16x8 f0_[2], f1_[2]; \
            f0_[0] = lds_rd128(B + (IMG), rowfrag_off(ln, 0, 0)); f0_[1] = lds_rd128(B + (IMG), rowfrag_off(ln, 1, 0)); \
            _Pragma("unroll") for (int ks_ = 0; ks_ < 8; ++ks_) { \
              if (ks_ + 1 < 8) { f1_[0] = lds_rd128(B + (IMG), rowfrag_off(ln, 0, ks_ + 1)); f1_[1] = lds_rd128(B + (IMG), rowfrag_off(ln, 1, ks_ + 1)); } \
              const bf16x8 sb_ = pack8(S[ks_ >> 1], ks_ & 1); \
              acc[0] = MFMA32(f0_[0], sb_, acc[0]); acc[1] = MFMA32(f0_[1], sb_, acc[1]); \
              f0_[0] = f1_[0]; f0_[1] = f1_[1]; } } while (0)
#define ROWS_T(acc, IMG) do { bf16x8 f0_[2], f1_[2];   \
            f0_[0] = lds_rd128(B + (IMG), rowfrag_off(ln, 0, 0)); f0_[1] = lds_rd128(B + (IMG), rowfrag_off(ln, 1, 0)); \
            _Pragma("unroll") for (int ks_ = 0; ks_ < 8; ++ks_) { \
              if (ks_ + 1 < 8) { f1_[0] = lds_rd128(B + (IMG), rowfrag_off(ln, 0, ks_ + 1)); f1_[1] = lds_rd128(B + (IMG), rowfrag_off(ln, 1, ks_ + 1)); } \
              const bf16x8 sb_ = pack8(S[ks_ >> 1], ks_ & 1); \
              acc[0] = MFMA32(sb_, f0_[0], acc[0]); acc[1] = MFMA32(sb_, f0_[1], acc[1]); \
              f0_[0] = f1_[0]; f0_[1] = f1_[1]; } } while (0)
#define STORE_OT(acc) do { _Pragma("unroll") for (int nt_ = 0; nt_ < 2; ++nt_) { bf16_t* orow_ = obt + (size_t)(32 * nt_) * D; \
            _Pragma("unroll") for (int g_ = 0; g_ < 4; ++g_) { u32x2 w_; w_.x = pk2(acc[nt_][4 * g_], acc[nt_][4 * g_ + 1]); w_.y = pk2(acc[nt_][4 * g_ + 2], acc[nt_][4 * g_ + 3]); \
              *(u32x2*)(orow_ + 8 * g_) = w_; } } } while (0)
#define S_UPDATE(X, SCL) do { bf16x8 g0_[4], g1_[4]; \
            _Pragma("unroll") for (int mt_ = 0; mt_ < 4; ++mt_) g0_[mt_] = lds_tr2(B + SC_K, ktr_off(ln, mt_, 0, 0), ktr_off(ln, mt_, 0, 1)); \
            _Pragma("unroll") for (int mt_ = 0; mt_ < 4; ++mt_) S[mt_] = S[mt_] * (SCL); \
            _Pragma("unroll") for (int ks_ = 0; ks_ < 4; ++ks_) { \
              if (ks_ + 1 < 4) { _Pragma("unroll") for (int mt_ = 0; mt_ < 4; ++mt_) g1_[mt_] = lds_tr2(B + SC_K, ktr_off(ln, mt_, ks_ + 1, 0), ktr_off(ln, mt_, ks_ + 1, 1)); } \
              _Pragma("unroll") for (int mt_ = 0; mt_ < 4; ++mt_) S[mt_] = MFMA32(g0_[mt_], X[ks_], S[mt_]); \
              _Pragma("unroll") for (int mt_ = 0; mt_ < 4; ++mt_) g0_[mt_] = g1_[mt_]; } } while (0)
        bf16x8 Bv[4];
        if (type) {
          const LAS float* eg = (const LAS float*)(B + SC_M + 16384); const LAS float* cgv = eg + 64; const float egl = eg[128];
          bf16x8 Br[4];
          { f32x16 ra[2]; ra[0] = zero16(); ra[1] = zero16();
            ROWS_AB(ra, SC_K);
#pragma unroll
            for (int mt = 0; mt < 2; ++mt) { rowscale(ra[mt], eg + 32 * mt, ln >> 5, -1.f); Br[2 * mt] = pack8(ra[mt], 0); Br[2 * mt + 1] = pack8(ra[mt], 1); } }
          SB_;
          LOAD_BV();
          bf16x8 tf[8];
#pragma unroll
          for (int i = 0; i < 8; ++i) tf[i] = lds_rd128(B + SC_M, i * 1024 + ln * 16);
          f32x16 vn[2]; vn[0] = zero16(); vn[1] = zero16();
#pragma unroll
          for (int ks = 0; ks < 4; ++ks)
#pragma unroll
            for (int mt = 0; mt < 2; ++mt) { vn[mt] = MFMA32(tf[mt * 4 + ks], Bv[ks], vn[mt]); vn[mt] = MFMA32(tf[mt * 4 + ks], Br[ks], vn[mt]); }
          SB_;
          bf16x8 Bn[4], Bc[4];
#pragma unroll
          for (int mt = 0; mt < 2; ++mt) { Bn[2 * mt] = pack8(vn[mt], 0); Bn[2 * mt + 1] = pack8(vn[mt], 1); rowscale(vn[mt], cgv + 32 * mt, ln >> 5, 1.f); Bc[2 * mt] = pack8(vn[mt], 0); Bc[2 * mt + 1] = pack8(vn[mt], 1); }
          SB_;
          f32x16 oa[2]; oa[0] = zero16(); oa[1] = zero16();
          ROWS_T(oa, SC_Q);
          SB_;
#pragma unroll
          for (int i = 0; i < 8; ++i) tf[i] = lds_rd128(B + SC_M, 8192 + i * 1024 + ln * 16);
#pragma unroll
          for (int nt = 0; nt < 2; ++nt) oa[nt] = oa[nt] * eg[32 * nt + (ln & 31)];
#pragma unroll
          for (int ks = 0; ks < 4; ++ks)
#pragma unroll
            for (int nt = 0; nt < 2; ++nt) oa[nt] = MFMA32(Bn[ks], tf[nt * 4 + ks], oa[nt]);
          SB_;
          { bf16_t* obt = O + ((size_t)gc * 64 + (ln & 31)) * D + h * DV + 128 * half + cb + 4 * (ln >> 5); STORE_OT(oa); }
          SB_;
          S_UPDATE(Bc, egl);
          SB_;
        } else {
          f32x16 oa[2]; oa[0] = zero16(); oa[1] = zero16();
          ROWS_T(oa, SC_Q);
          SB_;
          LOAD_BV();
          bf16x8 tf[8];
#pragma unroll
          for (int i = 0; i < 8; ++i) tf[i] = lds_rd128(B + SC_M, i * 1024 + ln * 16);
#pragma unroll
          for (int nt = 0; nt < 2; ++nt) oa[nt] = oa[nt] * qdec[32 * nt + (ln & 31)];
#pragma unroll
          for (int ks = 0; ks < 4; ++ks)
#pragma unroll
            for (int nt = 0; nt < 2; ++nt) oa[nt] = MFMA32(Bv[ks], tf[nt * 4 + ks], oa[nt]);
          SB_;
          { bf16_t* obt = O + ((size_t)gc * 64 + (ln & 31)) * D + h * DV + 128 * half + cb + 4 * (ln >> 5); STORE_OT(oa); }
          SB_;
          S_UPDATE(Bv, c64);
          SB_;
        }
#undef SB_
#undef STORE_O
#undef LOAD_BV
#undef ROWS_AB
#undef ROWS_T
#undef STORE_OT
#undef S_UPDATE
      }
      if (!lat && act) {
        int ln3 = lane_id(); asm volatile("" : "+v"(ln3)); const int hl3 = ln3 >> 5;
        float* so = (type ? NS_DN : NS_RET) + ((((size_t)sq * 2 + dir) * NH + h) * DK) * DV + 128 * half + cb + (ln3 & 31);
#pragma unroll
        for (int mt = 0; mt < 4; ++mt)
#pragma unroll
          for (int reg = 0; reg < 16; ++reg) so[(size_t)(32 * mt + srow(reg, hl3)) * DV] = S[mt][reg];
      }
    }
    if (G > 128 && bid >= 128) {
      asm volatile("s_waitcnt vmcnt(0)" ::: "memory");
      __syncthreads();
      int lane_c = lane_id(); asm volatile("" : "+v"(lane_c));
      late_weight_conversions(p, WGATE, WRO, WDO, WOUT, (bf16_t*)(ws + WS_WF1), (bf16_t*)(ws + WS_WF2), (LAS float*)(lds + wave * 16384), (bid - 128) * NWAVES + wave, (G - 128) * NWAVES, lane_c);
    }
  }
  GRID_BARRIER();

  bf16_t* GATES = QKV;
  {
    pg8::Gemm g{HB, WGATE, MTOT, 4096, D}; pg8::StaticOrder S; S.init(MTOT, 4096, G, bid);
    pg8::EpiBf16Act<1> E{GATES, LDG};
    pg8::gemm_phase<pg8::EpiBf16Act<1>, pg8::StaticOrder, true, true>(lds, g, S, E, wave);
  }
  GRID_BARRIER();

  bf16_t* AR = (bf16_t*)(ws + WS_AR); bf16_t* AD = (bf16_t*)(ws + WS_AD);
  {
    PHASE_TID();
    for (int m = gw; m < MTOT; m += ngw) {
      u32x2 rf[4], rb[4], df[4], db[4], gr[4], gd[4]; f32x4 gw4[4];
#pragma unroll
      for (int h = 0; h < 4; ++h) { const size_t base = (size_t)m * D + h * DV + 4 * lane;
        rf[h] = *(const u32x2*)(ORF + base); rb[h] = *(const u32x2*)(ORB + base); df[h] = *(const u32x2*)(ODF + base); db[h] = *(const u32x2*)(ODB + base);
        gr[h] = *(const u32x2*)(GATES + (size_t)m * LDG + G_RG + h * DV + 4 * lane); gd[h] = *(const u32x2*)(GATES + (size_t)m * LDG + G_DZ + h * DV + 4 * lane);
        gw4[h] = *(const f32x4*)(p.in[I_GNW] + h * DV + 4 * lane); }
      const f32x4 dw4 = *(const f32x4*)(p.in[I_DNW] + 4 * lane);
      float v[4][4], u[4][4], mu[4], rs[4], rd[4];
#pragma unroll
      for (int h = 0; h < 4; ++h) { v[h][0] = lo_bf(rf[h].x) + lo_bf(rb[h].x); v[h][1] = hi_bf(rf[h].x) + hi_bf(rb[h].x); v[h][2] = lo_bf(rf[h].y) + lo_bf(rb[h].y); v[h][3] = hi_bf(rf[h].y) + hi_bf(rb[h].y);
        u[h][0] = lo_bf(df[h].x) + lo_bf(db[h].x); u[h][1] = hi_bf(df[h].x) + hi_bf(db[h].x); u[h][2] = lo_bf(df[h].y) + lo_bf(db[h].y); u[h][3] = hi_bf(df[h].y) + hi_bf(db[h].y);
        mu[h] = (v[h][0] + v[h][1]) + (v[h][2] + v[h][3]); rd[h] = (u[h][0] * u[h][0] + u[h][1] * u[h][1]) + (u[h][2] * u[h][2] + u[h][3] * u[h][3]); }
#pragma unroll
      for (int o = 1; o < 64; o <<= 1) {
#pragma unroll
        for (int h = 0; h < 4; ++h) { mu[h] += __shfl_xor(mu[h], o); rd[h] += __shfl_xor(rd[h], o); } }
#pragma unroll
      for (int h = 0; h < 4; ++h) { mu[h] *= (1.f / DV); float q = 0.f;
#pragma unroll
        for (int e = 0; e < 4; ++e) { v[h][e] -= mu[h]; q += v[h][e] * v[h][e]; }
        rs[h] = q; }
#pragma unroll
      for (int o = 1; o < 64; o <<= 1) {
#pragma unroll
        for (int h = 0; h < 4; ++h) rs[h] += __shfl_xor(rs[h], o); }
#pragma unroll
      for (int h = 0; h < 4; ++h) { const size_t base = (size_t)m * D + h * DV + 4 * lane;
        const float r1 = rsqrtf(rs[h] * (1.f / DV) + EPS), r2 = rsqrtf(rd[h] * (1.f / DV) + EPS);
        u32x2 o; o.x = pk2(lo_bf(gr[h].x) * (v[h][0] * r1 * gw4[h].x), hi_bf(gr[h].x) * (v[h][1] * r1 * gw4[h].y)); o.y = pk2(lo_bf(gr[h].y) * (v[h][2] * r1 * gw4[h].z), hi_bf(gr[h].y) * (v[h][3] * r1 * gw4[h].w));
        *(u32x2*)(AR + base) = o;
        o.x = pk2(u[h][0] * r2 * dw4.x * lo_bf(gd[h].x), u[h][1] * r2 * dw4.y * hi_bf(gd[h].x)); o.y = pk2(u[h][2] * r2 * dw4.z * lo_bf(gd[h].y), u[h][3] * r2 * dw4.w * hi_bf(gd[h].y));
        *(u32x2*)(AD + base) = o; }
    }
  }
  GRID_BARRIER();

  bf16_t* T1 = HB;
  {
    pg8::Gemm g{AR, WRO, MTOT, D, D}; pg8::StaticOrder S; S.init(MTOT, D, G, bid);
    pg8::EpiGateMul E{T1, D, GATES + G_GR, LDG, nullptr};
    pg8::gemm_phase<pg8::EpiGateMul, pg8::StaticOrder, true, true>(lds, g, S, E, wave);
  }
  bf16_t* MERGED = T1;
  {
    pg8::Gemm g{AD, WDO, MTOT, D, D}; pg8::StaticOrder S; S.init(MTOT, D, G, bid);
    pg8::EpiGateMul E{MERGED, D, GATES + G_GD, LDG, T1};
    pg8::gemm_phase<pg8::EpiGateMul, pg8::StaticOrder, true, true>(lds, g, S, E, wave);
  }
  GRID_BARRIER();
  bf16_t* M1 = (bf16_t*)(ws + WS_O);
  bf16_t* X1B = (bf16_t*)(ws + WS_O + 24 * MiB);
  {
    pg8::Gemm g{MERGED, WOUT, MTOT, D, D}; pg8::StaticOrder S; S.init(MTOT, D, G, bid);
    pg8::EpiBf16Act<0> E{M1, D};
    pg8::gemm_phase<pg8::EpiBf16Act<0>, pg8::StaticOrder, true, true>(lds, g, S, E, wave);
  }
  GRID_BARRIER();

  bf16_t* WF1 = (bf16_t*)(ws + WS_WF1); bf16_t* WF2 = (bf16_t*)(ws + WS_WF2);
  {
    PHASE_TID();
    LAS float* scr = (LAS float*)(lds + wave * 16384);
    const float* nw1 = p.in[I_NORMW] + D; const float* nw2 = p.in[I_NORMW] + 2 * D;
    u32x2 mn[2][4]; f32x4 xn[2][4];
#define P7_LOAD(M0) do { _Pragma("unroll") for (int u = 0; u < 2; ++u) { const int m_ = ((M0) + u * ngw < MTOT) ? (M0) + u * ngw : gw; const float* xr_ = xrow(p, m_); const bf16_t* mr_ = M1 + (size_t)m_ * D; \
      _Pragma("unroll") for (int j = 0; j < 4; ++j) { const int c0 = 4 * lane + 256 * j; mn[u][j] = *(const u32x2*)(mr_ + c0); xn[u][j] = *(const f32x4*)(xr_ + c0); } } } while (0)
    P7_LOAD(gw);
    for (int m0 = gw; m0 < MTOT; m0 += 2 * ngw) {
      f32x4 v[2][4], xv[2][4], g1v[2][4]; float s[2] = {0.f, 0.f};
#pragma unroll
      for (int u = 0; u < 2; ++u)
#pragma unroll
        for (int j = 0; j < 4; ++j) { const u32x2 mw = mn[u][j]; v[u][j] = (f32x4){lo_bf(mw.x), hi_bf(mw.x), lo_bf(mw.y), hi_bf(mw.y)}; xv[u][j] = xn[u][j]; }
      P7_LOAD(m0 + 2 * ngw);
#pragma unroll
      for (int u = 0; u < 2; ++u) { const int m = (m0 + u * ngw < MTOT) ? m0 + u * ngw : m0; const float* md = MOD + (size_t)cond_of_row(m) * 6 * D;
#pragma unroll
        for (int j = 0; j < 4; ++j) { const int c0 = 4 * lane + 256 * j; g1v[u][j] = *(const f32x4*)(md + 2 * D + c0); } }
#pragma unroll
      for (int u = 0; u < 2; ++u)
#pragma unroll
        for (int j = 0; j < 4; ++j) s[u] += (v[u][j].x * v[u][j].x + v[u][j].y * v[u][j].y) + (v[u][j].z * v[u][j].z + v[u][j].w * v[u][j].w);
#pragma unroll
      for (int o = 1; o < 64; o <<= 1) { s[0] += __shfl_xor(s[0], o); s[1] += __shfl_xor(s[1], o); }
      float s2[2] = {0.f, 0.f};
#pragma unroll
      for (int u = 0; u < 2; ++u) { const int m = m0 + u * ngw; const float r = rsqrtf(s[u] * (1.f / D) + EPS);
#pragma unroll
        for (int j = 0; j < 4; ++j) { const int c0 = 4 * lane + 256 * j;
          v[u][j] = xv[u][j] + g1v[u][j] * (v[u][j] * r * *(const f32x4*)(nw1 + c0));
          if (m < MTOT) { u32x2 xo; xo.x = pk2(v[u][j].x, v[u][j].y); xo.y = pk2(v[u][j].z, v[u][j].w); *(u32x2*)(X1B + (size_t)m * D + c0) = xo; }
          s2[u] += (v[u][j].x * v[u][j].x + v[u][j].y * v[u][j].y) + (v[u][j].z * v[u][j].z + v[u][j].w * v[u][j].w); } }
#pragma unroll
      for (int o = 1; o < 64; o <<= 1) { s2[0] += __shfl_xor(s2[0], o); s2[1] += __shfl_xor(s2[1], o); }
#pragma unroll
      for (int u = 0; u < 2; ++u) { const int m = m0 + u * ngw; if (m >= MTOT) continue; const float* md = MOD + (size_t)cond_of_row(m) * 6 * D; const float r2 = rsqrtf(s2[u] * (1.f / D) + EPS);
#pragma unroll
        for (int j = 0; j < 4; ++j) { const int c0 = 4 * lane + 256 * j;
          const f32x4 h = v[u][j] * r2 * *(const f32x4*)(nw2 + c0) * (*(const f32x4*)(md + 4 * D + c0) + 1.f) + *(const f32x4*)(md + 3 * D + c0);
          u32x2 o; o.x = pk2(h.x, h.y); o.y = pk2(h.z, h.w); *(u32x2*)(HB + (size_t)m * D + c0) = o; } }
    }
  }
#undef P7_LOAD
  GRID_BARRIER();

  bf16_t* ACT = QKV;
  const bool TAIL_SPLIT = G >= 228;
  constexpr int MT_MAIN = 46, M_MAIN = MT_MAIN * 256;
  {
    const int M8 = TAIL_SPLIT ? M_MAIN : MTOT;
    pg8::Gemm g{HB, WF1, M8, 2 * DFF, D}; pg8::StaticOrder S; S.init(M8, 2 * DFF, G, bid);
    pg8::EpiSwiGLU E{ACT, DFF};
    pg8::gemm_phase<pg8::EpiSwiGLU, pg8::StaticOrder, true, true>(lds, g, S, E, wave);
  }
  GRID_BARRIER();
  bf16_t* F = (bf16_t*)(ws + WS_O); bf16_t* F1 = (bf16_t*)(ws + WS_F1);
  if (!TAIL_SPLIT || bid < MT_MAIN * 4) {
    const int M9 = TAIL_SPLIT ? M_MAIN : MTOT;
    pg8::Gemm g{ACT, WF2, M9, D, DFF}; pg8::StaticOrder S; S.init(M9, D, G, bid);
    pg8::EpiBf16Act<0> E{F, D};
    pg8::gemm_phase<pg8::EpiBf16Act<0>, pg8::StaticOrder, true, true>(lds, g, S, E, wave);
  } else if (bid < MT_MAIN * 4 + 44) {
    const int j = bid - MT_MAIN * 4;
    {
      pg8::Gemm g{HB, WF1, MTOT, 2 * DFF, D}; pg8::OneUnit S{MT_MAIN + j / 22, j % 22};
      pg8::EpiSwiGLU E{ACT, DFF};
      pg8::gemm_phase<pg8::EpiSwiGLU, pg8::OneUnit, true, true>(lds, g, S, E, wave);
    }
    asm volatile("s_waitcnt vmcnt(0)" ::: "memory");
    __syncthreads();
    if (wave == 0 && lane_id() == 0) {
      unsigned* cnt = (unsigned*)(p.ws + WS_BAR + 14336);
      __builtin_amdgcn_fence(__ATOMIC_RELEASE, "agent");
      asm volatile("s_waitcnt vmcnt(0)" ::: "memory");
      __hip_atomic_fetch_add(cnt, 1u, __ATOMIC_RELAXED, __HIP_MEMORY_SCOPE_AGENT);
      if (j < 24) {
        unsigned sp = 0;
        while (__hip_atomic_load(cnt, __ATOMIC_RELAXED, __HIP_MEMORY_SCOPE_AGENT) < 44u) { __builtin_amdgcn_s_sleep(2); if (++sp > (1u << 22)) break; }
        __builtin_amdgcn_fence(__ATOMIC_ACQUIRE, "agent");
        asm volatile("s_waitcnt vmcnt(0)" ::: "memory");
      }
    }
    __syncthreads();
    if (j < 24) {
      const int un = j / 3, kp = j % 3, k0 = kp == 0 ? 0 : (kp == 1 ? 1024 : 1920), kl = kp == 0 ? 1024 : 896;
      pg8::Gemm g{ACT + k0, WF2 + k0, MTOT, D, kl, DFF}; pg8::OneUnit S{MT_MAIN + (un >> 2), un & 3};
      pg8::EpiBf16Act<0> E{kp ? F1 + (size_t)(kp - 1) * 512 * D - (size_t)M_MAIN * D : F, D};
      pg8::gemm_phase<pg8::EpiBf16Act<0>, pg8::OneUnit, true, true>(lds, g, S, E, wave);
    }
  }
  GRID_BARRIER();
  {
    PHASE_TID();
    const float* nw3 = p.in[I_NORMW] + 3 * D;
    u32x2 fn[2][4], xn[2][4];
#define P10_LOAD(M0) do { _Pragma("unroll") for (int u = 0; u < 2; ++u) { const int m_ = ((M0) + u * ngw < MTOT) ? (M0) + u * ngw : gw; const bf16_t* fr_ = F + (size_t)m_ * D; const bf16_t* xr_ = X1B + (size_t)m_ * D; \
      _Pragma("unroll") for (int j = 0; j < 4; ++j) { const int c0 = 4 * lane + 256 * j; fn[u][j] = *(const u32x2*)(fr_ + c0); xn[u][j] = *(const u32x2*)(xr_ + c0); } } } while (0)
    P10_LOAD(gw);
    for (int m0 = gw; m0 < MTOT; m0 += 2 * ngw) {
      f32x4 v[2][4], xv[2][4], gv[2][4]; float s[2] = {0.f, 0.f};
#pragma unroll
      for (int u = 0; u < 2; ++u)
#pragma unroll
        for (int j = 0; j < 4; ++j) { const u32x2 fw = fn[u][j], xw = xn[u][j]; v[u][j] = (f32x4){lo_bf(fw.x), hi_bf(fw.x), lo_bf(fw.y), hi_bf(fw.y)}; xv[u][j] = (f32x4){lo_bf(xw.x), hi_bf(xw.x), lo_bf(xw.y), hi_bf(xw.y)}; }
      P10_LOAD(m0 + 2 * ngw);
#pragma unroll
      for (int u = 0; u < 2; ++u) { const int m = (m0 + u * ngw < MTOT) ? m0 + u * ngw : m0; const float* md = MOD + (size_t)cond_of_row(m) * 6 * D; const bf16_t* f1r = (TAIL_SPLIT && m >= M_MAIN) ? F1 + (size_t)(m - M_MAIN) * D : nullptr;
#pragma unroll
        for (int j = 0; j < 4; ++j) { const int c0 = 4 * lane + 256 * j; gv[u][j] = *(const f32x4*)(md + 5 * D + c0);
          if (f1r) { const u32x2 gw2 = *(const u32x2*)(f1r + c0), gw3 = *(const u32x2*)(f1r + 512 * D + c0); v[u][j] += (f32x4){lo_bf(gw2.x), hi_bf(gw2.x), lo_bf(gw2.y), hi_bf(gw2.y)} + (f32x4){lo_bf(gw3.x), hi_bf(gw3.x), lo_bf(gw3.y), hi_bf(gw3.y)}; } } }
#pragma unroll
      for (int u = 0; u < 2; ++u)
#pragma unroll
        for (int j = 0; j < 4; ++j) s[u] += (v[u][j].x * v[u][j].x + v[u][j].y * v[u][j].y) + (v[u][j].z * v[u][j].z + v[u][j].w * v[u][j].w);
#pragma unroll
      for (int o = 1; o < 64; o <<= 1) { s[0] += __shfl_xor(s[0], o); s[1] += __shfl_xor(s[1], o); }
#pragma unroll
      for (int u = 0; u < 2; ++u) { const int m = m0 + u * ngw; if (m >= MTOT) continue; const float r = rsqrtf(s[u] * (1.f / D) + EPS); float* orow = p.out + (size_t)m * D;
#pragma unroll
        for (int j = 0; j < 4; ++j) { const int c0 = 4 * lane + 256 * j; *(f32x4*)(orow + c0) = xv[u][j] + gv[u][j] * (v[u][j] * r * *(const f32x4*)(nw3 + c0)); } }
    }
#undef P10_LOAD
  }
}

extern "C" void kernel_launch(void* const* d_in, const int* in_sizes, int n_in, void* d_out, int out_size, void* d_ws, size_t ws_size, hipStream_t stream) {
  static int grid_blocks = 0;
  if (!grid_blocks) {
    int dev = 0, cus = 0, per_cu = 0;
    (void)hipGetDevice(&dev);
    (void)hipDeviceGetAttribute(&cus, hipDeviceAttributeMultiprocessorCount, dev);
    (void)hipFuncSetAttribute((const void*)fwd_megakernel, hipFuncAttributeMaxDynamicSharedMemorySize, LDS_BYTES);
    (void)hipOccupancyMaxActiveBlocksPerMultiprocessor(&per_cu, (const void*)fwd_megakernel, NTHREADS, LDS_BYTES);
    if (per_cu < 1) per_cu = 1;
    grid_blocks = cus * per_cu;
    if (n_in != 21 || ws_size < WS_END) fprintf(stderr, "kernel_launch: unexpected n_in %d / ws_size %zu\n", n_in, ws_size);
    fprintf(stderr, "kernel_launch: cus %d per_cu %d grid %d ws %zu out %d\n", cus, per_cu, grid_blocks, ws_size, out_size);
  }
  (void)hipMemsetAsync((unsigned char*)d_ws + WS_BAR, 0, 16384, stream);
  Params p{};
  for (int i = 0; i < 21; ++i) p.in[i] = (const float*)d_in[i];
  p.out = (float*)d_out; p.ws = (unsigned char*)d_ws;
  void* args[] = {&p};
  hipError_t e = hipLaunchCooperativeKernel((const void*)fwd_megakernel, dim3(grid_blocks), dim3(NTHREADS), args, LDS_BYTES, stream);
  if (e != hipSuccess) fprintf(stderr, "cooperative launch failed: %s (grid %d)\n", hipGetErrorString(e), grid_blocks);
}
```

Baseline: 859.8 us.

## Add nontemporal loads, software-pipeline weight transposes, hoist LDS and norm-weight reads

Makes many small scheduling and memory-hint changes across the megakernel. Streaming global reads and the final output store now use nontemporal hints. The weight transpose loop prefetches the next item's values into registers before processing the current one. Per-row scale vectors and norm weights are hoisted out of inner loops, and sched_barriers are added around MFMA and LDS loads. The triangular solve is rewritten with paired f32x2 accumulators. Together these aim to reduce cache pollution and memory latency stalls, at the cost of higher register pressure.

```diff
diff --git a/kernel.hip b/kernel.hip
--- a/kernel.hip
+++ b/kernel.hip
@@ -409,6 +409,10 @@
   for (int g4 = 0; g4 < 4; ++g4) { const f32x4 s = *(const LAS f32x4*)(vec + 8 * g4 + 4 * h);
     a[4 * g4] *= s.x * sgn; a[4 * g4 + 1] *= s.y * sgn; a[4 * g4 + 2] *= s.z * sgn; a[4 * g4 + 3] *= s.w * sgn; }
 }
+__device__ __forceinline__ void rowscale_pre(f32x16& a, const f32x4 (&s)[4], float sgn) {
+#pragma unroll
+  for (int g4 = 0; g4 < 4; ++g4) { a[4 * g4] *= s[g4].x * sgn; a[4 * g4 + 1] *= s[g4].y * sgn; a[4 * g4 + 2] *= s[g4].z * sgn; a[4 * g4 + 3] *= s[g4].w * sgn; }
+}
 __device__ __forceinline__ void stage_img_piece(const unsigned char* src, size_t pitch, LAS unsigned char* img, int pc, int lane) {
   const unsigned row = 4 * pc + (lane >> 4), chp = lane & 15, ch = chp ^ (((row & 3u) << 2) | ((row >> 2) & 3u));
   glds16(src + (size_t)row * pitch + ch * 16, img + 1024 * pc);
@@ -448,8 +452,11 @@
 }
 
 __device__ __forceinline__ void transpose_item(const float* W, int ldw, int K, int src_col0, bf16_t* WT, int dst_row0, int k0, LAS float* scr, int lane) {
-#pragma unroll 8
-  for (int i = 0; i < 32; ++i) { const int kk = 2 * i + (lane >> 5); scr[kk * 33 + (lane & 31)] = W[(size_t)(k0 + kk) * ldw + src_col0 + (lane & 31)]; }
+  float wv[32];
+#pragma unroll
+  for (int i = 0; i < 32; ++i) { const int kk = 2 * i + (lane >> 5); wv[i] = __builtin_nontemporal_load(&W[(size_t)(k0 + kk) * ldw + src_col0 + (lane & 31)]); }
+#pragma unroll
+  for (int i = 0; i < 32; ++i) { const int kk = 2 * i + (lane >> 5); scr[kk * 33 + (lane & 31)] = wv[i]; }
   asm volatile("s_waitcnt lgkmcnt(0)" ::: "memory");
   const int c = lane & 7;
 #pragma unroll
@@ -459,9 +466,32 @@
   asm volatile("s_waitcnt lgkmcnt(0)" ::: "memory");
 }
 
+template <class ItemFn> __device__ __forceinline__ void transpose_stream(int first, int stride, int items, ItemFn P, LAS float* scr, int lane) {
+  float wv[32];
+  const float* W; int ldw, K, sc0, dr0, k0; bf16_t* WT;
+  if (first < items) { P(first, W, ldw, K, sc0, WT, dr0, k0);
+#pragma unroll
+    for (int i = 0; i < 32; ++i) { const int kk = 2 * i + (lane >> 5); wv[i] = __builtin_nontemporal_load(&W[(size_t)(k0 + kk) * ldw + sc0 + (lane & 31)]); } }
+  for (int it = first; it < items; it += stride) {
+    bf16_t* WTc = WT; const int Kc = K, drc = dr0, k0c = k0;
+#pragma unroll
+    for (int i = 0; i < 32; ++i) { const int kk = 2 * i + (lane >> 5); scr[kk * 33 + (lane & 31)] = wv[i]; }
+    if (it + stride < items) { P(it + stride, W, ldw, K, sc0, WT, dr0, k0);
+#pragma unroll
+      for (int i = 0; i < 32; ++i) { const int kk = 2 * i + (lane >> 5); wv[i] = __builtin_nontemporal_load(&W[(size_t)(k0 + kk) * ldw + sc0 + (lane & 31)]); } }
+    asm volatile("s_waitcnt lgkmcnt(0)" ::: "memory");
+    const int c = lane & 7;
+#pragma unroll
+    for (int j = 0; j < 4; ++j) { const int n = (lane >> 3) + 8 * j; const LAS float* s = scr + (8 * c) * 33 + n;
+      u32x4 o; o.x = pk2(s[0 * 33], s[1 * 33]); o.y = pk2(s[2 * 33], s[3 * 33]); o.z = pk2(s[4 * 33], s[5 * 33]); o.w = pk2(s[6 * 33], s[7 * 33]);
+      *(u32x4*)(WTc + (size_t)(drc + n) * Kc + k0c + 8 * c) = o; }
+    asm volatile("s_waitcnt lgkmcnt(0)" ::: "memory");
+  }
+}
 template <class ColMap> __device__ __forceinline__ void transpose_matrix(const float* W, int ldw, int K, int N, bf16_t* WT, ColMap cm, LAS float* scr, int gw, int ngw, int lane) {
   const int nblk = N / 32, items = (K / 64) * nblk;
-  for (int it = gw; it < items; it += ngw) { const int kb = it / nblk, nb = it % nblk; transpose_item(W, ldw, K, cm(32 * nb), WT, 32 * nb, 64 * kb, scr, lane); }
+  transpose_stream(gw, ngw, items, [&](int it, const float*& W_, int& ldw_, int& K_, int& sc0_, bf16_t*& WT_, int& dr0_, int& k0_) {
+    const int kb = it / nblk, nb = it % nblk; W_ = W; ldw_ = ldw; K_ = K; sc0_ = cm(32 * nb); WT_ = WT; dr0_ = 32 * nb; k0_ = 64 * kb; }, scr, lane);
 }
 
 
@@ -522,7 +552,7 @@
         float acc[5] = {0.f, 0.f, 0.f, 0.f, 0.f};
         const float* wm = p.in[I_WMOD] + (size_t)(128 * wave + rpar) * 6 * D + col;
 #pragma unroll 16
-        for (int i = 0; i < 64; ++i) { const float wv = wm[(size_t)(2 * i) * 6 * D]; const int k = 128 * wave + 2 * i + rpar;
+        for (int i = 0; i < 64; ++i) { const float wv = __builtin_nontemporal_load(&wm[(size_t)(2 * i) * 6 * D]); const int k = 128 * wave + 2 * i + rpar;
 #pragma unroll
           for (int c = 0; c < 5; ++c) acc[c] += scond[c * D + k] * wv; }
 #pragma unroll
@@ -552,7 +582,7 @@
     f32x4 xn[4];
     if (gw < MTOT) { const float* xr0 = xrow(p, gw);
 #pragma unroll
-      for (int j = 0; j < 4; ++j) xn[j] = *(const f32x4*)(xr0 + 4 * lane + 256 * j); }
+      for (int j = 0; j < 4; ++j) xn[j] = __builtin_nontemporal_load((const f32x4*)(xr0 + 4 * lane + 256 * j)); }
     for (int m = gw; m < MTOT; m += ngw) {
       const float* md = MOD + (size_t)cond_of_row(m) * 6 * D;
       f32x4 x4[4], w4[4], sc4[4], sh4[4]; float s = 0.f;
@@ -563,7 +593,7 @@
       __builtin_amdgcn_sched_barrier(0);
       { const int mn = m + ngw < MTOT ? m + ngw : m; const float* xr1 = xrow(p, mn);
 #pragma unroll
-        for (int j = 0; j < 4; ++j) xn[j] = *(const f32x4*)(xr1 + 4 * lane + 256 * j); }
+        for (int j = 0; j < 4; ++j) xn[j] = __builtin_nontemporal_load((const f32x4*)(xr1 + 4 * lane + 256 * j)); }
       __builtin_amdgcn_sched_barrier(0);
 #pragma unroll
       for (int j = 0; j < 4; ++j) s += (x4[j].x * x4[j].x + x4[j].y * x4[j].y) + (x4[j].z * x4[j].z + x4[j].w * x4[j].w);
@@ -576,9 +606,14 @@
         const f32x4 h = x4[j] * r * w4[j] * (sc4[j] + 1.f) + sh4[j];
         u32x2 o; o.x = pk2(h.x, h.y); o.y = pk2(h.z, h.w);
         *(u32x2*)(HB + (size_t)m * D + c0) = o;
-#pragma unroll
-        for (int n = 0; n < 16; ++n) { const f32x4 wv = *(const LAS f32x4*)(wba + n * 1028 + c0); dots[n] += (h.x * wv.x + h.y * wv.y) + (h.z * wv.z + h.w * wv.w); }
-        __builtin_amdgcn_sched_barrier(0);
+        { f32x4 wv[16];
+#pragma unroll
+          for (int n = 0; n < 16; ++n) wv[n] = *(const LAS f32x4*)(wba + n * 1028 + c0);
+          __builtin_amdgcn_sched_barrier(0);
+#pragma unroll
+          for (int n = 0; n < 16; ++n) dots[n] += (h.x * wv[n].x + h.y * wv[n].y) + (h.z * wv[n].z + h.w * wv[n].w);
+          __builtin_amdgcn_sched_barrier(0);
+        }
       }
 #pragma unroll
       for (int i = 0; i < 8; ++i) { const bool up = lane & 32; const float snd = up ? dots[i] : dots[i + 8], kp = up ? dots[i + 8] : dots[i]; dots[i] = kp + __shfl_xor(snd, 32); }
@@ -772,7 +807,7 @@
       int lane_o = lane_id(); asm volatile("" : "+v"(lane_o));
       const int ln = lane_o; const bool flip = it & 1; const int cl = flip ? 63 - ln : ln;
       const float* Lm = (const float*)(LSCR + (size_t)it * LSCR_STRIDE);
-      float T[64], Lr[64];
+      f32x2 T2[32]; float Lr[64];
 #pragma unroll
       for (int i = 0; i < 64; ++i) Lr[i] = Lm[(flip ? 63 - i : i) * 64 + cl];
       const float bc = Lm[4096 + cl];
@@ -780,14 +815,18 @@
 #pragma unroll
       for (int i = 0; i < 64; ++i) {
         const float lrow = Lr[i];
-        float t0 = (ln == i) ? 1.f : 0.f, t1 = 0.f;
-#pragma unroll
-        for (int j = 0; j < i; ++j) { const float lj = __int_as_float(__builtin_amdgcn_readlane(__float_as_int(lrow), j)); if (j & 1) t1 -= lj * T[j]; else t0 -= lj * T[j]; }
-        T[i] = t0 + t1;
+        f32x2 acc = (f32x2){(ln == i) ? 1.f : 0.f, 0.f};
+#pragma unroll
+        for (int q = 0; 2 * q + 1 < i; ++q) {
+          const f32x2 l2 = (f32x2){__int_as_float(__builtin_amdgcn_readlane(__float_as_int(lrow), 2 * q)), __int_as_float(__builtin_amdgcn_readlane(__float_as_int(lrow), 2 * q + 1))};
+          acc -= l2 * T2[q]; }
+        float t = acc.x + acc.y;
+        if (i & 1) t -= __int_as_float(__builtin_amdgcn_readlane(__float_as_int(lrow), i - 1)) * T2[i >> 1].x;
+        if (i & 1) T2[i >> 1].y = t; else T2[i >> 1].x = t;
         __builtin_amdgcn_sched_barrier(0);
       }
 #pragma unroll
-      for (int i = 0; i < 64; ++i) tl[(flip ? 63 - i : i) * 72 + cl] = (unsigned short)f2bf(T[i] * bc);
+      for (int i = 0; i < 64; ++i) tl[(flip ? 63 - i : i) * 72 + cl] = (unsigned short)f2bf(((i & 1) ? T2[i >> 1].y : T2[i >> 1].x) * bc);
       asm volatile("s_waitcnt lgkmcnt(0)" ::: "memory");
       unsigned char* blob = MATS_DN + (size_t)it * DN_BLOB;
       const int frow = ln & 31, fhq = ln >> 5;
@@ -858,8 +897,10 @@
             f0_[0] = lds_rd128(B + (IMG), rowfrag_off(ln, 0, 0)); f0_[1] = lds_rd128(B + (IMG), rowfrag_off(ln, 1, 0)); \
             _Pragma("unroll") for (int ks_ = 0; ks_ < 8; ++ks_) { \
               if (ks_ + 1 < 8) { f1_[0] = lds_rd128(B + (IMG), rowfrag_off(ln, 0, ks_ + 1)); f1_[1] = lds_rd128(B + (IMG), rowfrag_off(ln, 1, ks_ + 1)); } \
+              __builtin_amdgcn_sched_barrier(0);             \
               const bf16x8 sb_ = pack8(S[ks_ >> 1], ks_ & 1); \
               acc[0] = MFMA32(sb_, f0_[0], acc[0]); acc[1] = MFMA32(sb_, f0_[1], acc[1]); \
+              __builtin_amdgcn_sched_barrier(0); \
               f0_[0] = f1_[0]; f0_[1] = f1_[1]; } } while (0)
 #define STORE_OT(acc) do { _Pragma("unroll") for (int nt_ = 0; nt_ < 2; ++nt_) { bf16_t* orow_ = obt + (size_t)(32 * nt_) * D; \
             _Pragma("unroll") for (int g_ = 0; g_ < 4; ++g_) { u32x2 w_; w_.x = pk2(acc[nt_][4 * g_], acc[nt_][4 * g_ + 1]); w_.y = pk2(acc[nt_][4 * g_ + 2], acc[nt_][4 * g_ + 3]); \
@@ -875,15 +916,27 @@
         if (type) {
           const LAS float* eg = (const LAS float*)(B + SC_M + 16384); const LAS float* cgv = eg + 64; const float egl = eg[128];
           bf16x8 Br[4];
+          f32x4 egv[2][4];
+#pragma unroll
+          for (int mt = 0; mt < 2; ++mt)
+#pragma unroll
+            for (int g4 = 0; g4 < 4; ++g4) egv[mt][g4] = *(const LAS f32x4*)(eg + 32 * mt + 8 * g4 + 4 * (ln >> 5));
+          __builtin_amdgcn_sched_barrier(0);
           { f32x16 ra[2]; ra[0] = zero16(); ra[1] = zero16();
             ROWS_AB(ra, SC_K);
 #pragma unroll
-            for (int mt = 0; mt < 2; ++mt) { rowscale(ra[mt], eg + 32 * mt, ln >> 5, -1.f); Br[2 * mt] = pack8(ra[mt], 0); Br[2 * mt + 1] = pack8(ra[mt], 1); } }
+            for (int mt = 0; mt < 2; ++mt) { rowscale_pre(ra[mt], egv[mt], -1.f); Br[2 * mt] = pack8(ra[mt], 0); Br[2 * mt + 1] = pack8(ra[mt], 1); } }
           SB_;
           LOAD_BV();
           bf16x8 tf[8];
 #pragma unroll
           for (int i = 0; i < 8; ++i) tf[i] = lds_rd128(B + SC_M, i * 1024 + ln * 16);
+          f32x4 cgq[2][4];
+#pragma unroll
+          for (int mt = 0; mt < 2; ++mt)
+#pragma unroll
+            for (int g4 = 0; g4 < 4; ++g4) cgq[mt][g4] = *(const LAS f32x4*)(cgv + 32 * mt + 8 * g4 + 4 * (ln >> 5));
+          __builtin_amdgcn_sched_barrier(0);
           f32x16 vn[2]; vn[0] = zero16(); vn[1] = zero16();
 #pragma unroll
           for (int ks = 0; ks < 4; ++ks)
@@ -892,15 +945,16 @@
           SB_;
           bf16x8 Bn[4], Bc[4];
 #pragma unroll
-          for (int mt = 0; mt < 2; ++mt) { Bn[2 * mt] = pack8(vn[mt], 0); Bn[2 * mt + 1] = pack8(vn[mt], 1); rowscale(vn[mt], cgv + 32 * mt, ln >> 5, 1.f); Bc[2 * mt] = pack8(vn[mt], 0); Bc[2 * mt + 1] = pack8(vn[mt], 1); }
+          for (int mt = 0; mt < 2; ++mt) { Bn[2 * mt] = pack8(vn[mt], 0); Bn[2 * mt + 1] = pack8(vn[mt], 1); rowscale_pre(vn[mt], cgq[mt], 1.f); Bc[2 * mt] = pack8(vn[mt], 0); Bc[2 * mt + 1] = pack8(vn[mt], 1); }
           SB_;
           f32x16 oa[2]; oa[0] = zero16(); oa[1] = zero16();
           ROWS_T(oa, SC_Q);
           SB_;
 #pragma unroll
           for (int i = 0; i < 8; ++i) tf[i] = lds_rd128(B + SC_M, 8192 + i * 1024 + ln * 16);
-#pragma unroll
-          for (int nt = 0; nt < 2; ++nt) oa[nt] = oa[nt] * eg[32 * nt + (ln & 31)];
+          const float ego0 = eg[ln & 31], ego1 = eg[32 + (ln & 31)];
+          __builtin_amdgcn_sched_barrier(0);
+          oa[0] = oa[0] * ego0; oa[1] = oa[1] * ego1;
 #pragma unroll
           for (int ks = 0; ks < 4; ++ks)
 #pragma unroll
@@ -918,8 +972,9 @@
           bf16x8 tf[8];
 #pragma unroll
           for (int i = 0; i < 8; ++i) tf[i] = lds_rd128(B + SC_M, i * 1024 + ln * 16);
-#pragma unroll
-          for (int nt = 0; nt < 2; ++nt) oa[nt] = oa[nt] * qdec[32 * nt + (ln & 31)];
+          const float qd0 = qdec[ln & 31], qd1 = qdec[32 + (ln & 31)];
+          __builtin_amdgcn_sched_barrier(0);
+          oa[0] = oa[0] * qd0; oa[1] = oa[1] * qd1;
 #pragma unroll
           for (int ks = 0; ks < 4; ++ks)
 #pragma unroll
@@ -971,8 +1026,8 @@
       u32x2 rf[4], rb[4], df[4], db[4], gr[4], gd[4]; f32x4 gw4[4];
 #pragma unroll
       for (int h = 0; h < 4; ++h) { const size_t base = (size_t)m * D + h * DV + 4 * lane;
-        rf[h] = *(const u32x2*)(ORF + base); rb[h] = *(const u32x2*)(ORB + base); df[h] = *(const u32x2*)(ODF + base); db[h] = *(const u32x2*)(ODB + base);
-        gr[h] = *(const u32x2*)(GATES + (size_t)m * LDG + G_RG + h * DV + 4 * lane); gd[h] = *(const u32x2*)(GATES + (size_t)m * LDG + G_DZ + h * DV + 4 * lane);
+        rf[h] = __builtin_nontemporal_load((const u32x2*)(ORF + base)); rb[h] = __builtin_nontemporal_load((const u32x2*)(ORB + base)); df[h] = __builtin_nontemporal_load((const u32x2*)(ODF + base)); db[h] = __builtin_nontemporal_load((const u32x2*)(ODB + base));
+        gr[h] = __builtin_nontemporal_load((const u32x2*)(GATES + (size_t)m * LDG + G_RG + h * DV + 4 * lane)); gd[h] = __builtin_nontemporal_load((const u32x2*)(GATES + (size_t)m * LDG + G_DZ + h * DV + 4 * lane));
         gw4[h] = *(const f32x4*)(p.in[I_GNW] + h * DV + 4 * lane); }
       const f32x4 dw4 = *(const f32x4*)(p.in[I_DNW] + 4 * lane);
       float v[4][4], u[4][4], mu[4], rs[4], rd[4];
@@ -1031,9 +1086,12 @@
     PHASE_TID();
     LAS float* scr = (LAS float*)(lds + wave * 16384);
     const float* nw1 = p.in[I_NORMW] + D; const float* nw2 = p.in[I_NORMW] + 2 * D;
+    f32x4 nw1v[4], nw2v[4];
+#pragma unroll
+    for (int j = 0; j < 4; ++j) { nw1v[j] = *(const f32x4*)(nw1 + 4 * lane + 256 * j); nw2v[j] = *(const f32x4*)(nw2 + 4 * lane + 256 * j); }
     u32x2 mn[2][4]; f32x4 xn[2][4];
 #define P7_LOAD(M0) do { _Pragma("unroll") for (int u = 0; u < 2; ++u) { const int m_ = ((M0) + u * ngw < MTOT) ? (M0) + u * ngw : gw; const float* xr_ = xrow(p, m_); const bf16_t* mr_ = M1 + (size_t)m_ * D; \
-      _Pragma("unroll") for (int j = 0; j < 4; ++j) { const int c0 = 4 * lane + 256 * j; mn[u][j] = *(const u32x2*)(mr_ + c0); xn[u][j] = *(const f32x4*)(xr_ + c0); } } } while (0)
+      _Pragma("unroll") for (int j = 0; j < 4; ++j) { const int c0 = 4 * lane + 256 * j; mn[u][j] = __builtin_nontemporal_load((const u32x2*)(mr_ + c0)); xn[u][j] = __builtin_nontemporal_load((const f32x4*)(xr_ + c0)); } } } while (0)
     P7_LOAD(gw);
     for (int m0 = gw; m0 < MTOT; m0 += 2 * ngw) {
       f32x4 v[2][4], xv[2][4], g1v[2][4]; float s[2] = {0.f, 0.f};
@@ -1041,11 +1099,13 @@
       for (int u = 0; u < 2; ++u)
 #pragma unroll
         for (int j = 0; j < 4; ++j) { const u32x2 mw = mn[u][j]; v[u][j] = (f32x4){lo_bf(mw.x), hi_bf(mw.x), lo_bf(mw.y), hi_bf(mw.y)}; xv[u][j] = xn[u][j]; }
+#pragma unroll
+      for (int u = 0; u < 2; ++u) { const int m = (m0 + u * ngw < MTOT) ? m0 + u * ngw : m0; const float* md = MOD + (size_t)cond_of_row(m) * 6 * D;
+#pragma unroll
+        for (int j = 0; j < 4; ++j) { const int c0 = 4 * lane + 256 * j; g1v[u][j] = *(const f32x4*)(md + 2 * D + c0); } }
+      __builtin_amdgcn_sched_barrier(0);
       P7_LOAD(m0 + 2 * ngw);
-#pragma unroll
-      for (int u = 0; u < 2; ++u) { const int m = (m0 + u * ngw < MTOT) ? m0 + u * ngw : m0; const float* md = MOD + (size_t)cond_of_row(m) * 6 * D;
-#pragma unroll
-        for (int j = 0; j < 4; ++j) { const int c0 = 4 * lane + 256 * j; g1v[u][j] = *(const f32x4*)(md + 2 * D + c0); } }
+      __builtin_amdgcn_sched_barrier(0);
 #pragma unroll
       for (int u = 0; u < 2; ++u)
 #pragma unroll
@@ -1057,7 +1117,7 @@
       for (int u = 0; u < 2; ++u) { const int m = m0 + u * ngw; const float r = rsqrtf(s[u] * (1.f / D) + EPS);
 #pragma unroll
         for (int j = 0; j < 4; ++j) { const int c0 = 4 * lane + 256 * j;
-          v[u][j] = xv[u][j] + g1v[u][j] * (v[u][j] * r * *(const f32x4*)(nw1 + c0));
+          v[u][j] = xv[u][j] + g1v[u][j] * (v[u][j] * r * nw1v[j]);
           if (m < MTOT) { u32x2 xo; xo.x = pk2(v[u][j].x, v[u][j].y); xo.y = pk2(v[u][j].z, v[u][j].w); *(u32x2*)(X1B + (size_t)m * D + c0) = xo; }
           s2[u] += (v[u][j].x * v[u][j].x + v[u][j].y * v[u][j].y) + (v[u][j].z * v[u][j].z + v[u][j].w * v[u][j].w); } }
 #pragma unroll
@@ -1066,7 +1126,7 @@
       for (int u = 0; u < 2; ++u) { const int m = m0 + u * ngw; if (m >= MTOT) continue; const float* md = MOD + (size_t)cond_of_row(m) * 6 * D; const float r2 = rsqrtf(s2[u] * (1.f / D) + EPS);
 #pragma unroll
         for (int j = 0; j < 4; ++j) { const int c0 = 4 * lane + 256 * j;
-          const f32x4 h = v[u][j] * r2 * *(const f32x4*)(nw2 + c0) * (*(const f32x4*)(md + 4 * D + c0) + 1.f) + *(const f32x4*)(md + 3 * D + c0);
+          const f32x4 h = v[u][j] * r2 * nw2v[j] * (*(const f32x4*)(md + 4 * D + c0) + 1.f) + *(const f32x4*)(md + 3 * D + c0);
           u32x2 o; o.x = pk2(h.x, h.y); o.y = pk2(h.z, h.w); *(u32x2*)(HB + (size_t)m * D + c0) = o; } }
     }
   }
@@ -1122,9 +1182,12 @@
   {
     PHASE_TID();
     const float* nw3 = p.in[I_NORMW] + 3 * D;
+    f32x4 nw3v[4];
+#pragma unroll
+    for (int j = 0; j < 4; ++j) nw3v[j] = *(const f32x4*)(nw3 + 4 * lane + 256 * j);
     u32x2 fn[2][4], xn[2][4];
 #define P10_LOAD(M0) do { _Pragma("unroll") for (int u = 0; u < 2; ++u) { const int m_ = ((M0) + u * ngw < MTOT) ? (M0) + u * ngw : gw; const bf16_t* fr_ = F + (size_t)m_ * D; const bf16_t* xr_ = X1B + (size_t)m_ * D; \
-      _Pragma("unroll") for (int j = 0; j < 4; ++j) { const int c0 = 4 * lane + 256 * j; fn[u][j] = *(const u32x2*)(fr_ + c0); xn[u][j] = *(const u32x2*)(xr_ + c0); } } } while (0)
+      _Pragma("unroll") for (int j = 0; j < 4; ++j) { const int c0 = 4 * lane + 256 * j; fn[u][j] = __builtin_nontemporal_load((const u32x2*)(fr_ + c0)); xn[u][j] = __builtin_nontemporal_load((const u32x2*)(xr_ + c0)); } } } while (0)
     P10_LOAD(gw);
     for (int m0 = gw; m0 < MTOT; m0 += 2 * ngw) {
       f32x4 v[2][4], xv[2][4], gv[2][4]; float s[2] = {0.f, 0.f};
@@ -1132,11 +1195,17 @@
       for (int u = 0; u < 2; ++u)
 #pragma unroll
         for (int j = 0; j < 4; ++j) { const u32x2 fw = fn[u][j], xw = xn[u][j]; v[u][j] = (f32x4){lo_bf(fw.x), hi_bf(fw.x), lo_bf(fw.y), hi_bf(fw.y)}; xv[u][j] = (f32x4){lo_bf(xw.x), hi_bf(xw.x), lo_bf(xw.y), hi_bf(xw.y)}; }
+#pragma unroll
+      for (int u = 0; u < 2; ++u) { const int m = (m0 + u * ngw < MTOT) ? m0 + u * ngw : m0; const float* md = MOD + (size_t)cond_of_row(m) * 6 * D;
+#pragma unroll
+        for (int j = 0; j < 4; ++j) gv[u][j] = *(const f32x4*)(md + 5 * D + 4 * lane + 256 * j); }
+      __builtin_amdgcn_sched_barrier(0);
       P10_LOAD(m0 + 2 * ngw);
-#pragma unroll
-      for (int u = 0; u < 2; ++u) { const int m = (m0 + u * ngw < MTOT) ? m0 + u * ngw : m0; const float* md = MOD + (size_t)cond_of_row(m) * 6 * D; const bf16_t* f1r = (TAIL_SPLIT && m >= M_MAIN) ? F1 + (size_t)(m - M_MAIN) * D : nullptr;
-#pragma unroll
-        for (int j = 0; j < 4; ++j) { const int c0 = 4 * lane + 256 * j; gv[u][j] = *(const f32x4*)(md + 5 * D + c0);
+      __builtin_amdgcn_sched_barrier(0);
+#pragma unroll
+      for (int u = 0; u < 2; ++u) { const int m = (m0 + u * ngw < MTOT) ? m0 + u * ngw : m0; const bf16_t* f1r = (TAIL_SPLIT && m >= M_MAIN) ? F1 + (size_t)(m - M_MAIN) * D : nullptr;
+#pragma unroll
+        for (int j = 0; j < 4; ++j) { const int c0 = 4 * lane + 256 * j;
           if (f1r) { const u32x2 gw2 = *(const u32x2*)(f1r + c0), gw3 = *(const u32x2*)(f1r + 512 * D + c0); v[u][j] += (f32x4){lo_bf(gw2.x), hi_bf(gw2.x), lo_bf(gw2.y), hi_bf(gw2.y)} + (f32x4){lo_bf(gw3.x), hi_bf(gw3.x), lo_bf(gw3.y), hi_bf(gw3.y)}; } } }
 #pragma unroll
       for (int u = 0; u < 2; ++u)
@@ -1147,7 +1216,7 @@
 #pragma unroll
       for (int u = 0; u < 2; ++u) { const int m = m0 + u * ngw; if (m >= MTOT) continue; const float r = rsqrtf(s[u] * (1.f / D) + EPS); float* orow = p.out + (size_t)m * D;
 #pragma unroll
-        for (int j = 0; j < 4; ++j) { const int c0 = 4 * lane + 256 * j; *(f32x4*)(orow + c0) = xv[u][j] + gv[u][j] * (v[u][j] * r * *(const f32x4*)(nw3 + c0)); } }
+        for (int j = 0; j < 4; ++j) { const int c0 = 4 * lane + 256 * j; __builtin_nontemporal_store(xv[u][j] + gv[u][j] * (v[u][j] * r * nw3v[j]), (f32x4*)(orow + c0)); } }
     }
 #undef P10_LOAD
   }
```

Measured after the change: 817.0 us. -5.0%, faster.
